# Optimization experiments

Measured on AMD Instinct MI355X. Metric: run time of the kernel, lower is better.

The kernel has to match this reference:

```python
"""Hybrid diffusion-backbone trunk over latent tokens with a context prefix.

Each layer is one post-normalised (DeepNorm) mixer sub-layer with adaLN modulation:
  u = x*(1+scale)+shift; one combined input projection feeds three parallel branches
  (A) grouped-query softmax attention with per-head RMS-normed q/k and 2-D axial rotary,
  (B) bidirectional multi-scale retention (chunkwise recurrent form),
  (C) bidirectional Mamba-2 SSD (grouped heads, centred depthwise conv on x/B/C, gated RMSNorm).
  Each branch has its own SiLU gate path, is projected to D_MODEL, merged by per-channel sigmoid
  gates computed from u, then passed through one output projection;
  x <- LayerNorm(alpha*x + gate*y).
Context tokens share all layer weights, are modulated by c_ctx, and read only context tokens;
latent tokens read all latent and all context tokens (recurrent scans start from the final context state).

Inputs: x (BATCH, SEQ, D_MODEL), c (BATCH, D_MODEL), ctx (BATCH, CTX_LEN, D_MODEL), c_ctx (D_MODEL,),
plus per-layer parameters stacked on a leading DEPTH axis.
Output: latent stream (BATCH, SEQ, D_MODEL).
"""
import jax, jax.numpy as jnp
from jax import lax
import numpy as np

D_MODEL = 2048
BATCH = 2
SEQ = 8192
DEPTH = 4

GRID_W = 64
CTX_LEN = 256

HEAD_DIM = 128
ATTN_HEADS = 8
ATTN_KV_HEADS = 2
ATTN_WIDTH = ATTN_HEADS * HEAD_DIM
ATTN_KV_WIDTH = ATTN_KV_HEADS * HEAD_DIM
Q_BLOCK = 128
ROPE_BASE = 10000.0

RET_HEADS = 4
RET_QK_DIM = 128
RET_V_DIM = 256
RET_QK_WIDTH = RET_HEADS * RET_QK_DIM
RET_V_WIDTH = RET_HEADS * RET_V_DIM

SSM_INNER = 1024
SSM_HEAD_DIM = 64
SSM_HEADS = SSM_INNER // SSM_HEAD_DIM
SSM_GROUPS = 2
SSM_HPG = SSM_HEADS // SSM_GROUPS
SSM_STATE = 128
SSM_CONV = 5
SSM_CONV_CH = SSM_INNER + 2 * SSM_GROUPS * SSM_STATE

CHUNK = 128
BRANCH_WIDTH = 1024
N_BRANCHES = 3

IN_SPLITS = (ATTN_WIDTH, ATTN_KV_WIDTH, ATTN_KV_WIDTH, ATTN_WIDTH,
             RET_QK_WIDTH, RET_QK_WIDTH, RET_V_WIDTH, RET_V_WIDTH,
             SSM_INNER, SSM_GROUPS * SSM_STATE, SSM_GROUPS * SSM_STATE,
             2 * SSM_HEADS, SSM_INNER,
             N_BRANCHES * D_MODEL)
IN_WIDTH = sum(IN_SPLITS)
IN_INDICES = [int(i) for i in np.cumsum(IN_SPLITS)[:-1]]

DEEPNORM_ALPHA = (2 * DEPTH) ** 0.25
DEEPNORM_BETA = (8 * DEPTH) ** -0.25
NORM_EPS = 1e-6


def _standardize(x):
    xf = x.astype(jnp.float32)
    mu = jnp.mean(xf, -1, keepdims=True)
    var = jnp.mean(jnp.square(xf - mu), -1, keepdims=True)
    return ((xf - mu) * lax.rsqrt(var + NORM_EPS)).astype(x.dtype)


def _layer_norm(x, g, b):
    return _standardize(x) * g + b


def _rms_normalize(x):
    xf = x.astype(jnp.float32)
    return (xf * lax.rsqrt(jnp.mean(xf * xf, -1, keepdims=True) + NORM_EPS)).astype(x.dtype)


def _axial_rope_tables(rows, dtype):
    row = jnp.repeat(jnp.arange(rows, dtype=jnp.float32), GRID_W)
    col = jnp.tile(jnp.arange(GRID_W, dtype=jnp.float32), rows)
    n_freq = HEAD_DIM // 4
    inv = ROPE_BASE ** (-jnp.arange(n_freq, dtype=jnp.float32) / n_freq)
    ang_r = row[:, None] * inv
    ang_c = col[:, None] * inv
    ang = jnp.concatenate([ang_r, ang_r, ang_c, ang_c], -1)
    return jnp.cos(ang).astype(dtype), jnp.sin(ang).astype(dtype)


def _apply_axial_rope(x, cos, sin):
    half = x.shape[-1] // 2
    quarter = half // 2
    def rot(z):
        return jnp.concatenate([-z[..., quarter:], z[..., :quarter]], -1)
    xrot = jnp.concatenate([rot(x[..., :half]), rot(x[..., half:])], -1)
    return x * cos[:, None, :] + xrot * sin[:, None, :]


def _dwconv(u, w, b):
    pad = (SSM_CONV - 1) // 2
    out = lax.conv_general_dilated(u, w[:, None, :], window_strides=(1,), padding=[(pad, pad)],
                                   dimension_numbers=('NWC', 'WIO', 'NWC'),
                                   feature_group_count=u.shape[-1])
    return out + b


def _attend_blocks(q, keys, vals):
    B, Lq, Hq, Dh = q.shape
    G = Hq // ATTN_KV_HEADS
    qb = q.reshape(B, Lq // Q_BLOCK, Q_BLOCK, ATTN_KV_HEADS, G, Dh).transpose(1, 0, 3, 4, 2, 5)
    scale = Dh ** -0.5
    def block(qblk):
        s = jnp.einsum('bhgqd,bkhd->bhgqk', qblk, keys).astype(jnp.float32) * scale
        p = jax.nn.softmax(s, axis=-1).astype(vals.dtype)
        return jnp.einsum('bhgqk,bkhd->bhgqd', p, vals)
    o = lax.map(block, qb)
    return o.transpose(1, 0, 4, 2, 3, 5).reshape(B, Lq, Hq * Dh)


def _chunked_scan(q, k, v, log_a, s0):
    '''Chunked linear recurrence h_t = exp(a_t) h_{t-1} + k_t^T v_t, y_t = q_t h_t.
    q, k (B, L, G, N); v (B, L, G, Hg, P); log_a (B, L, G, Hg) float32; s0 (B, G, Hg, N, P).'''
    B, L, G, N = q.shape
    nc = L // CHUNK
    def chunks(t):
        return jnp.moveaxis(t.reshape(B, nc, CHUNK, *t.shape[2:]), 1, 0)
    lower = jnp.tril(jnp.ones((CHUNK, CHUNK), dtype=bool))
    def body(state, inp):
        qc, kc, vc, ac = inp
        acum = jnp.cumsum(ac, axis=1)
        at = jnp.moveaxis(acum, 1, -1)
        diff = at[..., :, None] - at[..., None, :]
        decay = jnp.exp(jnp.where(lower, diff, -jnp.inf)).astype(vc.dtype)
        scores = jnp.einsum('bign,bjgn->bgij', qc, kc)
        y = jnp.einsum('bghij,bjghp->bighp', scores[:, :, None] * decay, vc)
        y = y + jnp.einsum('bign,bghnp->bighp', qc, state) * jnp.exp(acum)[..., None].astype(vc.dtype)
        last = acum[:, -1]
        w = jnp.exp(last[:, None] - acum).astype(vc.dtype)
        new = state * jnp.exp(last)[..., None, None].astype(state.dtype) \
            + jnp.einsum('bjgn,bjgh,bjghp->bghnp', kc, w, vc)
        return new, y
    s_final, ys = lax.scan(body, s0, (chunks(q), chunks(k), chunks(v), chunks(log_a)))
    y = jnp.moveaxis(ys, 0, 1).reshape(B, L, *v.shape[2:])
    return y, s_final


def _two_way(q, k, v_f, v_b, la_f, la_b, s0_f, s0_b):
    y_f, s_f = _chunked_scan(q, k, v_f, la_f, s0_f)
    fl = lambda t: jnp.flip(t, axis=1)
    y_b, s_b = _chunked_scan(fl(q), fl(k), fl(v_b), fl(la_b), s0_b)
    return y_f + fl(y_b), s_f, s_b


def _prepare(u, w_in, q_norm_w, k_norm_w, conv_w, conv_b, rope):
    B, L, _ = u.shape
    (aq, ak, av, ag, rq, rk, rv, rg, sx, sb, sc, sdt, sz, mg) = jnp.split(u @ w_in, IN_INDICES, axis=-1)
    aq = _rms_normalize(aq.reshape(B, L, ATTN_HEADS, HEAD_DIM)) * q_norm_w
    ak = _rms_normalize(ak.reshape(B, L, ATTN_KV_HEADS, HEAD_DIM)) * k_norm_w
    av = av.reshape(B, L, ATTN_KV_HEADS, HEAD_DIM)
    rq = rq.reshape(B, L, RET_HEADS, RET_QK_DIM)
    rk = rk.reshape(B, L, RET_HEADS, RET_QK_DIM) * (RET_QK_DIM ** -0.5)
    if rope is not None:
        cos, sin = rope
        aq, ak, rq, rk = (_apply_axial_rope(t, cos, sin) for t in (aq, ak, rq, rk))
    rv = rv.reshape(B, L, RET_HEADS, 1, RET_V_DIM)
    xbc = jax.nn.silu(_dwconv(jnp.concatenate([sx, sb, sc], -1), conv_w, conv_b))
    sx, sb, sc = jnp.split(xbc, [SSM_INNER, SSM_INNER + SSM_GROUPS * SSM_STATE], axis=-1)
    return {'aq': aq, 'ak': ak, 'av': av, 'ag': ag, 'rq': rq, 'rk': rk, 'rv': rv, 'rg': rg,
            'sx': sx, 'sb': sb, 'sc': sc, 'sdt': sdt, 'sz': sz, 'mg': mg}


def _retention(t, log_decay, s0_f, s0_b):
    B, L = t['rq'].shape[:2]
    la_f, la_b = (jnp.broadcast_to(log_decay[d].astype(jnp.float32)[:, None], (B, L, RET_HEADS, 1))
                  for d in range(2))
    return _two_way(t['rq'], t['rk'], t['rv'], t['rv'], la_f, la_b, s0_f, s0_b)


def _ssd(t, dt_bias, a_log, d_skip, s0_f, s0_b):
    B, L = t['sx'].shape[:2]
    x = t['sx'].reshape(B, L, SSM_GROUPS, SSM_HPG, SSM_HEAD_DIM)
    bm = t['sb'].reshape(B, L, SSM_GROUPS, SSM_STATE)
    cm = t['sc'].reshape(B, L, SSM_GROUPS, SSM_STATE)
    dt = jax.nn.softplus(t['sdt'].astype(jnp.float32).reshape(B, L, 2, SSM_HEADS)
                         + dt_bias.astype(jnp.float32))
    la = (dt * -jnp.exp(a_log.astype(jnp.float32))).reshape(B, L, 2, SSM_GROUPS, SSM_HPG)
    dt = dt.reshape(B, L, 2, SSM_GROUPS, SSM_HPG).astype(x.dtype)
    v_f = x * dt[:, :, 0, :, :, None]
    v_b = x * dt[:, :, 1, :, :, None]
    y, s_f, s_b = _two_way(cm, bm, v_f, v_b, la[:, :, 0], la[:, :, 1], s0_f, s0_b)
    y = y + d_skip.reshape(SSM_GROUPS, SSM_HPG, 1) * x
    return y, s_f, s_b


def _merge(t, attn, ret, ssm, ret_gn_w, ssm_norm_w, w_branch, w_out):
    B, L = attn.shape[:2]
    a = attn * jax.nn.silu(t['ag'])
    r = _standardize(ret.reshape(B, L, RET_HEADS, RET_V_DIM)).reshape(B, L, RET_V_WIDTH) \
        * ret_gn_w * jax.nn.silu(t['rg'])
    s = ssm.reshape(B, L, SSM_INNER) * jax.nn.silu(t['sz'])
    s = _rms_normalize(s.reshape(B, L, SSM_GROUPS, SSM_INNER // SSM_GROUPS)).reshape(B, L, SSM_INNER) * ssm_norm_w
    gates = jax.nn.sigmoid(t['mg'].reshape(B, L, N_BRANCHES, D_MODEL))
    merged = gates[:, :, 0] * (a @ w_branch[0]) + gates[:, :, 1] * (r @ w_branch[1]) \
        + gates[:, :, 2] * (s @ w_branch[2])
    return merged @ w_out


def _layer(x, xc, c, c_ctx, rope, ada_w, ada_b, w_in, q_norm_w, k_norm_w, ret_log_decay, ret_gn_w,
           conv_w, conv_b, dt_bias, a_log, d_skip, ssm_norm_w, w_branch, w_out, ln_g, ln_b, update_ctx):
    B = x.shape[0]
    shift, scale, gate = jnp.split(jax.nn.silu(c) @ ada_w + ada_b, 3, axis=-1)
    shift_c, scale_c, gate_c = jnp.split(jax.nn.silu(c_ctx) @ ada_w + ada_b, 3, axis=-1)
    u = x * (1 + scale[:, None]) + shift[:, None]
    uc = xc * (1 + scale_c) + shift_c
    t = _prepare(u, w_in, q_norm_w, k_norm_w, conv_w, conv_b, rope)
    tc = _prepare(uc, w_in, q_norm_w, k_norm_w, conv_w, conv_b, None)

    zr = jnp.zeros((B, RET_HEADS, 1, RET_QK_DIM, RET_V_DIM), x.dtype)
    zs = jnp.zeros((B, SSM_GROUPS, SSM_HPG, SSM_STATE, SSM_HEAD_DIM), x.dtype)
    ret_c, ret_sf, ret_sb = _retention(tc, ret_log_decay, zr, zr)
    ssm_c, ssm_sf, ssm_sb = _ssd(tc, dt_bias, a_log, d_skip, zs, zs)

    attn = _attend_blocks(t['aq'], jnp.concatenate([t['ak'], tc['ak']], axis=1),
                          jnp.concatenate([t['av'], tc['av']], axis=1))
    ret, _, _ = _retention(t, ret_log_decay, ret_sf, ret_sb)
    ssm, _, _ = _ssd(t, dt_bias, a_log, d_skip, ssm_sf, ssm_sb)
    y = _merge(t, attn, ret, ssm, ret_gn_w, ssm_norm_w, w_branch, w_out)
    x_new = _layer_norm(DEEPNORM_ALPHA * x + gate[:, None] * y, ln_g, ln_b)

    if update_ctx:
        attn_c = _attend_blocks(tc['aq'], tc['ak'], tc['av'])
        yc = _merge(tc, attn_c, ret_c, ssm_c, ret_gn_w, ssm_norm_w, w_branch, w_out)
        xc = _layer_norm(DEEPNORM_ALPHA * xc + gate_c * yc, ln_g, ln_b)
    return x_new, xc


def setup_inputs(seed: int = 0) -> dict:
    key = jax.random.key(seed)
    ks = jax.random.split(key, 24)
    f32 = jnp.float32
    def nrm(k, shape, s):
        return s * jax.random.normal(k, shape, f32)
    x = nrm(ks[0], (BATCH, SEQ, D_MODEL), 1.0)
    c = nrm(ks[1], (BATCH, D_MODEL), 1.0)
    ctx = nrm(ks[2], (BATCH, CTX_LEN, D_MODEL), 1.0)
    c_ctx = nrm(ks[3], (D_MODEL,), 1.0)
    ada_w = nrm(ks[4], (DEPTH, D_MODEL, 3 * D_MODEL), D_MODEL ** -0.5)
    ada_b = nrm(ks[5], (DEPTH, 3 * D_MODEL), 0.02)
    w_in = nrm(ks[6], (DEPTH, D_MODEL, IN_WIDTH), D_MODEL ** -0.5)
    attn_q_norm = 1.0 + nrm(ks[7], (DEPTH, HEAD_DIM), 0.02)
    attn_k_norm = 1.0 + nrm(ks[8], (DEPTH, HEAD_DIM), 0.02)
    base = jnp.log1p(-(2.0 ** (-5.0 - jnp.arange(RET_HEADS, dtype=f32))))
    ret_log_decay = base * (1.0 + nrm(ks[9], (DEPTH, 2, RET_HEADS), 0.05))
    ret_gn_w = 1.0 + nrm(ks[10], (DEPTH, RET_V_WIDTH), 0.02)
    ssm_conv_w = nrm(ks[11], (DEPTH, SSM_CONV, SSM_CONV_CH), SSM_CONV ** -0.5)
    ssm_conv_b = nrm(ks[12], (DEPTH, SSM_CONV_CH), 0.02)
    dt0 = jnp.exp(jax.random.uniform(ks[13], (DEPTH, 2, SSM_HEADS), f32, np.log(1e-3), np.log(1e-1)))
    ssm_dt_bias = dt0 + jnp.log(-jnp.expm1(-dt0))
    ssm_a_log = jnp.log(jax.random.uniform(ks[14], (DEPTH, 2, SSM_HEADS), f32, 1.0, 16.0))
    ssm_d = 1.0 + nrm(ks[15], (DEPTH, SSM_HEADS), 0.1)
    ssm_norm_w = 1.0 + nrm(ks[16], (DEPTH, SSM_INNER), 0.02)
    w_branch = nrm(ks[17], (DEPTH, N_BRANCHES, BRANCH_WIDTH, D_MODEL), DEEPNORM_BETA * BRANCH_WIDTH ** -0.5)
    w_out = nrm(ks[18], (DEPTH, D_MODEL, D_MODEL), DEEPNORM_BETA * D_MODEL ** -0.5)
    ln_g = 1.0 + nrm(ks[19], (DEPTH, D_MODEL), 0.02)
    ln_b = nrm(ks[20], (DEPTH, D_MODEL), 0.02)
    return {'x': x, 'c': c, 'ctx': ctx, 'c_ctx': c_ctx, 'ada_w': ada_w, 'ada_b': ada_b, 'w_in': w_in,
            'attn_q_norm': attn_q_norm, 'attn_k_norm': attn_k_norm, 'ret_log_decay': ret_log_decay,
            'ret_gn_w': ret_gn_w, 'ssm_conv_w': ssm_conv_w, 'ssm_conv_b': ssm_conv_b,
            'ssm_dt_bias': ssm_dt_bias, 'ssm_a_log': ssm_a_log, 'ssm_d': ssm_d, 'ssm_norm_w': ssm_norm_w,
            'w_branch': w_branch, 'w_out': w_out, 'ln_g': ln_g, 'ln_b': ln_b}


def reference(x, c, ctx, c_ctx, ada_w, ada_b, w_in, attn_q_norm, attn_k_norm, ret_log_decay, ret_gn_w,
              ssm_conv_w, ssm_conv_b, ssm_dt_bias, ssm_a_log, ssm_d, ssm_norm_w, w_branch, w_out,
              ln_g, ln_b):
    rows = x.shape[1] // GRID_W
    rope = _axial_rope_tables(rows, x.dtype)
    xc = ctx
    for l in range(DEPTH):
        x, xc = _layer(x, xc, c, c_ctx, rope, ada_w[l], ada_b[l], w_in[l], attn_q_norm[l], attn_k_norm[l],
                       ret_log_decay[l], ret_gn_w[l], ssm_conv_w[l], ssm_conv_b[l], ssm_dt_bias[l],
                       ssm_a_log[l], ssm_d[l], ssm_norm_w[l], w_branch[l], w_out[l], ln_g[l], ln_b[l],
                       l < DEPTH - 1)
    return x
```

## Files before the change

### kernel.hip

```cpp
#include <hip/hip_runtime.h>
#include <hip/hip_bf16.h>
#include <hip/hip_cooperative_groups.h>
#include <cstdio>
#include <cstdint>
namespace cg = cooperative_groups;

typedef unsigned short bf16_t;
typedef short bf16x8 __attribute__((ext_vector_type(8)));
typedef short s16x4 __attribute__((ext_vector_type(4)));
typedef float f32x4 __attribute__((ext_vector_type(4)));
typedef unsigned u32x4 __attribute__((ext_vector_type(4)));
typedef unsigned u32x2 __attribute__((ext_vector_type(2)));

constexpr int NBATCH = 2, LSEQ = 8192, CTXL = 256, LT = LSEQ + CTXL  , MROWS = NBATCH * LT  , DM = 2048, DEPTH = 4;
constexpr int INW = 14368, NTC = 14592  ;
constexpr int C_AQ = 0, C_AK = 1024, C_AV = 1280, C_AG = 1536, C_RQ = 2560, C_RK = 3072, C_RV = 3584, C_RG = 4608, C_SX = 5632, C_SZ = 7168, C_MG = 8192, C_DT = 14336;
constexpr int XBCW = 1536, NCH = 66  ;
constexpr float NEPS = 1e-6f, DN_ALPHA = 1.6817928305074290f  ;
#ifndef REP_INPROJ
#define REP_INPROJ 1
#endif
#ifndef REP_ATTN
#define REP_ATTN 1
#endif
#ifndef REP_SOUT
#define REP_SOUT 1
#endif
#ifndef REP_G23
#define REP_G23 1
#endif
#ifndef REP_SYNC
#define REP_SYNC 0
#endif
#ifndef REP_LN
#define REP_LN 1
#endif
constexpr int LDS_BYTES = 152 * 1024 + 256;

constexpr size_t al256(size_t x) { return (x + 255) / 256 * 256; }
constexpr size_t SZ_WIN = (size_t)NTC * DM * 2, SZ_WBR = (size_t)3 * DM * 1024 * 2, SZ_WOUT = (size_t)DM * DM * 2;
constexpr size_t WS_WIN = 0;
constexpr size_t WS_WBR = WS_WIN + DEPTH * SZ_WIN;
constexpr size_t WS_WOUT = WS_WBR + DEPTH * SZ_WBR;
constexpr size_t WS_T = WS_WOUT + DEPTH * SZ_WOUT;
constexpr size_t WS_XBC = WS_T + (size_t)MROWS * NTC * 2;
constexpr size_t WS_U = WS_XBC + (size_t)MROWS * XBCW * 2;
constexpr size_t WS_XR = WS_U + (size_t)MROWS * DM * 2;
constexpr size_t WS_BR = WS_XR + (size_t)MROWS * DM * 4;
constexpr size_t WS_MG = WS_BR + (size_t)3 * MROWS * 1024 * 2;
constexpr size_t WS_KC = WS_MG + (size_t)MROWS * DM * 2;
constexpr size_t WS_VC = WS_KC + (size_t)NBATCH * 2 * LT * 128 * 2;
constexpr size_t WS_ST = WS_VC + (size_t)NBATCH * 2 * LT * 128 * 2;
constexpr size_t WS_DT = WS_ST + (size_t)NBATCH * NCH * 32 * 2 * 8192 * 2;
constexpr size_t WS_CT = WS_DT + (size_t)MROWS * 32 * 4;
constexpr size_t WS_ADAP = al256(WS_CT + (size_t)NBATCH * NCH * 32 * 2 * 4);
constexpr size_t WS_MOD = WS_ADAP + (size_t)16 * DEPTH * 3 * 6144 * 4;
constexpr size_t WS_ROPE = WS_MOD + (size_t)DEPTH * 3 * 6144 * 4;
constexpr size_t WS_SSQ = WS_ROPE + (size_t)128 * 32 * 2 * 4;
constexpr size_t WS_BAR = al256(WS_SSQ + (size_t)MROWS * 4 * 4);
constexpr size_t WS_END = WS_BAR + 16384;

struct Params {
    const float *x, *c, *ctx, *c_ctx, *ada_w, *ada_b, *w_in, *qn, *kn, *rld, *rgn, *cw, *cb, *dtb, *alog, *dsk, *snw, *wbr, *wout, *lng, *lnb;
    float* out; unsigned char* ws;
};

__device__ __forceinline__ float bf2f(bf16_t v) { return __uint_as_float(((unsigned)v) << 16); }
__device__ __forceinline__ float bflo(unsigned w) { return __uint_as_float(w << 16); }
__device__ __forceinline__ float bfhi(unsigned w) { return __uint_as_float(w & 0xffff0000u); }
__device__ __forceinline__ unsigned cvt_pk(float lo, float hi) { unsigned r; asm volatile("v_cvt_pk_bf16_f32 %0, %1, %2" : "=v"(r) : "v"(lo), "v"(hi)); return r; }
__device__ __forceinline__ bf16_t f2bf(float f) { return (bf16_t)(cvt_pk(f, 0.f) & 0xffffu); }
__device__ __forceinline__ float silu_f(float x) { return x / (1.f + __expf(-x)); }
__device__ __forceinline__ bf16x8 pack8(const float* v) { u32x4 w = {cvt_pk(v[0], v[1]), cvt_pk(v[2], v[3]), cvt_pk(v[4], v[5]), cvt_pk(v[6], v[7])}; return *reinterpret_cast<bf16x8*>(&w); }
__device__ __forceinline__ void unpack8(bf16x8 x, float* v) { u32x4 w = *reinterpret_cast<u32x4*>(&x);
    v[0] = bflo(w.x); v[1] = bfhi(w.x); v[2] = bflo(w.y); v[3] = bfhi(w.y); v[4] = bflo(w.z); v[5] = bfhi(w.z); v[6] = bflo(w.w); v[7] = bfhi(w.w); }
__device__ __forceinline__ float wave_sum(float v) {
#pragma unroll
    for (int o = 32; o >= 1; o >>= 1) v += __shfl_xor(v, o);
    return v; }
__device__ __forceinline__ int tid_() { int t = threadIdx.x; asm volatile("" : "+v"(t)); return t; }

namespace pg8 {
#define PG8_LAS __attribute__((address_space(3)))
constexpr int BM = 256, BK = 64, HALF = 128, HTB = HALF * BK * 2  , STAGE_BYTES = 8 * HTB;
__device__ __forceinline__ int lds_byte(int r, int c) { const int st = (r >> 4) * 2 + (c >> 5), rr = r & 15, cc = c & 31, ob = rr * 64 + cc * 2; return st * 1024 + (ob ^ (((ob >> 9) & 1) << 5)); }
__device__ __forceinline__ void stage_rc(int b, int& R, int& C) { const int st = b / 1024, sb = b % 1024, swz = sb ^ (((sb >> 9) & 1) << 5); R = (st >> 1) * 16 + swz / 64; C = (st & 1) * 32 + (swz % 64) / 2; }
__device__ __forceinline__ int perm32(int rho) { const int n = rho >> 4, i = rho & 15; return 8 * (i >> 2) + 4 * n + (i & 3); }
struct Unit { int pm, pn, seg; };
struct Gemm { const bf16_t* A; const bf16_t* Bt; int K, ld; size_t segA, segB, half; };

struct StaticOrder {
    int nM, nN, nwg, G, c;
    __device__ void init(int nM_, int nN_, int G_, int c_) { nM = nM_; nN = nN_; nwg = nM * nN; G = G_; c = c_; }
    __device__ bool next(int i, Unit& u) const {
        const long L = (long)i * G + c; if (L >= nwg) return false;
        int wgid = (int)L; { const int q = nwg / 8, r = nwg % 8, xcd = wgid % 8, off = wgid / 8; wgid = (xcd < r ? xcd * (q + 1) : r * (q + 1) + (xcd - r) * q) + off; }
        const int nig = 8 * nN, gid = wgid / nig, fm = gid * 8, gsz = (nM - fm) < 8 ? (nM - fm) : 8;
        u.pm = fm + ((wgid % nig) % gsz); u.pn = (wgid % nig) / gsz; u.seg = 0; return true;
    }
};
struct TileSegOrder {
    int ntiles, nseg, G, c, skipctx;
    __device__ void init(int nMt, int nseg_, int G_, int c_, int skipctx_) { ntiles = nMt * 8; nseg = nseg_; G = G_; c = c_; skipctx = skipctx_; }
    __device__ bool next(int i, Unit& u) const {
        const int ir = i / nseg; const long t = (long)ir * G + c; if (t >= ntiles) return false;
        int pm = (int)t / 8; if (skipctx && pm >= 32) pm += 1;
        u.pm = pm; u.pn = (int)t % 8; u.seg = i % nseg; return true;
    }
};

struct EpiT {
    static constexpr bool PERM = true;
    bf16_t* O;
    __device__ __forceinline__ bool operator()(f32x4 (&acc)[2][2][4][2], const Unit& u, int wr, int wc, int fr, int fq) const {
        const int row0 = u.pm * BM + wr * 64 + fr, col0 = u.pn * BM + wc * 32 + 8 * fq;
#pragma unroll
        for (int ai = 0; ai < 2; ++ai)
#pragma unroll
            for (int m = 0; m < 4; ++m) { bf16_t* rowp = O + (size_t)(row0 + ai * HALF + m * 16) * NTC + col0;
#pragma unroll
                for (int bj = 0; bj < 2; ++bj) { const f32x4 v0 = acc[ai][bj][m][0], v1 = acc[ai][bj][m][1];
                    u32x4 w; w.x = cvt_pk(v0[0], v0[1]); w.y = cvt_pk(v0[2], v0[3]); w.z = cvt_pk(v1[0], v1[1]); w.w = cvt_pk(v1[2], v1[3]);
                    *(u32x4*)(rowp + bj * HALF) = w; } }
        return true;
    }
};
struct EpiGate {
    static constexpr bool PERM = true;
    const bf16_t* T; bf16_t* O; const float* SSQ;
    __device__ __forceinline__ bool operator()(f32x4 (&acc)[2][2][4][2], const Unit& u, int wr, int wc, int fr, int fq) const {
        const int seg = u.seg;
        if (seg == 0 || seg == 2) return false;
        const int row0 = u.pm * BM + wr * 64 + fr, col0 = u.pn * BM + wc * 32 + 8 * fq;
#pragma unroll
        for (int ai = 0; ai < 2; ++ai)
#pragma unroll
            for (int m = 0; m < 4; ++m) { const int row = row0 + ai * HALF + m * 16; const bf16_t* gp = T + (size_t)row * NTC + C_MG + col0;
                const f32x4 sq = *(const f32x4*)(SSQ + (size_t)row * 4);
                const float rho0 = rsqrtf((sq[0] + sq[1]) * (1.f / 512.f) + NEPS), rho1 = rsqrtf((sq[2] + sq[3]) * (1.f / 512.f) + NEPS);
#pragma unroll
                for (int bj = 0; bj < 2; ++bj) {
                    float f[8];
                    if (seg == 1) { float x[8], y[8]; unpack8(*(const bf16x8*)(gp + bj * HALF), x); unpack8(*(const bf16x8*)(gp + DM + bj * HALF), y);
#pragma unroll
                        for (int e = 0; e < 8; ++e) f[e] = (1.f + __expf(-y[e])) / (1.f + __expf(-x[e]));
                    } else if (seg == 3) { float x[8], y[8]; unpack8(*(const bf16x8*)(gp + DM + bj * HALF), x); unpack8(*(const bf16x8*)(gp + 2 * DM + bj * HALF), y);
                        const float ir = 1.f / rho0;
#pragma unroll
                        for (int e = 0; e < 8; ++e) f[e] = ir * (1.f + __expf(-y[e])) / (1.f + __expf(-x[e]));
                    } else if (seg == 4) { const float q = rho0 / rho1;
#pragma unroll
                        for (int e = 0; e < 8; ++e) f[e] = q;
                    } else { float x[8]; unpack8(*(const bf16x8*)(gp + 2 * DM + bj * HALF), x);
#pragma unroll
                        for (int e = 0; e < 8; ++e) f[e] = rho1 / (1.f + __expf(-x[e]));
                    }
                    f32x4 v0 = acc[ai][bj][m][0], v1 = acc[ai][bj][m][1];
#pragma unroll
                    for (int e = 0; e < 4; ++e) { v0[e] *= f[e]; v1[e] *= f[4 + e]; }
                    acc[ai][bj][m][0] = v0; acc[ai][bj][m][1] = v1;
                    if (seg == 5) { u32x4 w; w.x = cvt_pk(v0[0], v0[1]); w.y = cvt_pk(v0[2], v0[3]); w.z = cvt_pk(v1[0], v1[1]); w.w = cvt_pk(v1[2], v1[3]);
                        *(u32x4*)(O + (size_t)row * DM + col0 + bj * HALF) = w; }
                } }
        return seg == 5;
    }
};
struct EpiOut {
    static constexpr bool PERM = false;
    const float* XR; const float* gate; float* V;
    __device__ __forceinline__ bool operator()(f32x4 (&acc)[2][2][4][2], const Unit& u, int wr, int wc, int fr, int fq) const {
        const int row0 = u.pm * BM + wr * 64 + fr, col0 = u.pn * BM + wc * 32 + 4 * fq;
        const int set = (u.pm % 33 == 32) ? 2 : u.pm / 33;
        const float* gp = gate + set * 6144 + col0;
        f32x4 gv[2][2];
#pragma unroll
        for (int bj = 0; bj < 2; ++bj)
#pragma unroll
            for (int n = 0; n < 2; ++n) gv[bj][n] = *(const f32x4*)(gp + bj * HALF + n * 16);
#pragma unroll
        for (int ai = 0; ai < 2; ++ai)
#pragma unroll
            for (int m = 0; m < 4; ++m) { const size_t ro = (size_t)(row0 + ai * HALF + m * 16) * DM + col0;
#pragma unroll
                for (int bj = 0; bj < 2; ++bj)
#pragma unroll
                    for (int n = 0; n < 2; ++n) { const f32x4 xv = *(const f32x4*)(XR + ro + bj * HALF + n * 16);
                        *(f32x4*)(V + ro + bj * HALF + n * 16) = xv * DN_ALPHA + gv[bj][n] * acc[ai][bj][m][n]; } }
        return true;
    }
};

template <class Epi, class Sched>
__device__ __forceinline__ void gemm_phase(PG8_LAS unsigned char* lds, const Gemm g, const Sched& S, const Epi& E) {
    const int tid = tid_(), wid = __builtin_amdgcn_readfirstlane(tid >> 6), lane = tid & 63, wr = wid >> 2, wc = wid & 3, fr = lane & 15, fq = lane >> 4;
    const int K = g.K, nt = K / BK;
    unsigned voffA[2], voffB[2];
#pragma unroll
    for (int i = 0; i < 2; ++i) { int R, C; stage_rc(tid * 16 + i * 8192, R, C); const int Rb = Epi::PERM ? ((R & ~31) + perm32(R & 31)) : R;
        voffA[i] = (unsigned)(R * g.ld + C) * 2u; voffB[i] = (unsigned)(Rb * g.ld + C) * 2u; }
    const size_t kstep = (size_t)(BK * 2);
    const size_t hstep = (size_t)HALF * g.ld * 2;
    const size_t tstep = 2 * hstep;
    const unsigned ldsw = (unsigned)wid * 1024u;
    const int aoff = lds_byte(wr * 64 + fr, fq * 8), boff = lds_byte(wc * 32 + fr, fq * 8);
#define PG8_SA(b, h) (((b) * 2 + (h)) * HTB)
#define PG8_SB(b, h) ((4 + (b) * 2 + (h)) * HTB)
#define PG8_STAGE(bufoff, gbase, voff) do { _Pragma("unroll") for (int _i = 0; _i < 2; ++_i) \
        __builtin_amdgcn_global_load_lds((const unsigned*)((const char*)(gbase) + (voff)[_i]), (PG8_LAS unsigned*)(lds + (bufoff) + ldsw + _i * 8192), 16, 0, 0); } while (0)
#define PG8_LDA(dst, b, h) do { _Pragma("unroll") for (int m = 0; m < 4; ++m) _Pragma("unroll") for (int k = 0; k < 2; ++k) dst[m][k] = *(const PG8_LAS bf16x8*)(lds + PG8_SA(b, h) + aoff + m * 2048 + k * 1024); } while (0)
#define PG8_LDB(dst, b, h) do { _Pragma("unroll") for (int n = 0; n < 2; ++n) _Pragma("unroll") for (int k = 0; k < 2; ++k) dst[n][k] = *(const PG8_LAS bf16x8*)(lds + PG8_SB(b, h) + boff + n * 2048 + k * 1024); } while (0)
#define PG8_MMA(ai, bj, At, Bt) do { __builtin_amdgcn_s_setprio(1); _Pragma("unroll") for (int m = 0; m < 4; ++m) _Pragma("unroll") for (int n = 0; n < 2; ++n) _Pragma("unroll") for (int k = 0; k < 2; ++k) \
        acc[ai][bj][m][n] = __builtin_amdgcn_mfma_f32_16x16x32_bf16(Bt[n][k], At[m][k], acc[ai][bj][m][n], 0, 0, 0); __builtin_amdgcn_s_setprio(0); } while (0)
#define PG8_WAIT_V(n) asm volatile("s_waitcnt vmcnt(" #n ")" ::: "memory")
#define PG8_WAIT_L(n) asm volatile("s_waitcnt lgkmcnt(" #n ")" ::: "memory")
#define PG8_BAR __builtin_amdgcn_s_barrier()
#define PG8_SCHED __builtin_amdgcn_sched_barrier(0)
    Unit cur, nxt; int ui = 0;
    if (!S.next(0, cur)) return;
    f32x4 acc[2][2][4][2];
#pragma unroll
    for (int a = 0; a < 2; ++a)
#pragma unroll
        for (int b = 0; b < 2; ++b)
#pragma unroll
            for (int m = 0; m < 4; ++m)
#pragma unroll
                for (int n = 0; n < 2; ++n) acc[a][b][m][n] = (f32x4){0.f, 0.f, 0.f, 0.f};
    bf16x8 At[4][2], B0[2][2], B1[2][2];
    const char* cA = (const char*)g.A + (size_t)cur.pm * tstep + (size_t)(cur.seg >> 1) * g.segA + (size_t)(cur.seg & 1) * g.half; const char* cB = (const char*)g.Bt + (size_t)cur.pn * tstep + (size_t)(cur.seg >> 1) * g.segB + (size_t)(cur.seg & 1) * g.half;
    PG8_STAGE(PG8_SB(0, 0), cB, voffB); PG8_STAGE(PG8_SA(0, 0), cA, voffA); PG8_STAGE(PG8_SB(0, 1), cB + hstep, voffB); PG8_STAGE(PG8_SA(0, 1), cA + hstep, voffA);
    if (wr == 1) PG8_BAR;
    PG8_WAIT_V(4); PG8_BAR;
    PG8_STAGE(PG8_SB(1, 0), cB + kstep, voffB); PG8_STAGE(PG8_SA(1, 0), cA + kstep, voffA); PG8_STAGE(PG8_SB(1, 1), cB + hstep + kstep, voffB);
    PG8_WAIT_V(6); PG8_BAR;
    for (;;) {
        const bool has_next = S.next(ui + 1, nxt);
        const char* nA = has_next ? (const char*)g.A + (size_t)nxt.pm * tstep + (size_t)(nxt.seg >> 1) * g.segA + (size_t)(nxt.seg & 1) * g.half : cA; const char* nB = has_next ? (const char*)g.Bt + (size_t)nxt.pn * tstep + (size_t)(nxt.seg >> 1) * g.segB + (size_t)(nxt.seg & 1) * g.half : cB;
        for (int t = 0; t < nt; t += 2) {
            const bool last = (t == nt - 2);
            const char* a1 = cA + (size_t)(t + 1) * kstep;
            const char* a2 = last ? nA : cA + (size_t)(t + 2) * kstep; const char* b2 = last ? nB : cB + (size_t)(t + 2) * kstep;
            const char* a3 = a2 + kstep; const char* b3 = b2 + kstep;

            PG8_LDB(B0, 0, 0); PG8_SCHED; PG8_LDA(At, 0, 0); PG8_STAGE(PG8_SA(1, 1), a1 + hstep, voffA);
            PG8_WAIT_L(8); PG8_BAR; PG8_WAIT_L(0); PG8_MMA(0, 0, At, B0); PG8_BAR; PG8_SCHED;
            PG8_LDB(B1, 0, 1); PG8_STAGE(PG8_SB(0, 0), b2, voffB);
            PG8_BAR; PG8_WAIT_L(0); PG8_MMA(0, 1, At, B1); PG8_BAR;
            PG8_LDA(At, 0, 1); PG8_STAGE(PG8_SA(0, 0), a2, voffA);
            PG8_BAR; PG8_WAIT_L(0); PG8_MMA(1, 0, At, B0); PG8_BAR; PG8_SCHED;
            PG8_STAGE(PG8_SB(0, 1), b2 + hstep, voffB);
            PG8_WAIT_V(6); PG8_BAR; PG8_MMA(1, 1, At, B1); PG8_BAR;
            PG8_LDB(B0, 1, 0); PG8_SCHED; PG8_LDA(At, 1, 0); PG8_STAGE(PG8_SA(0, 1), a2 + hstep, voffA);
            PG8_WAIT_L(8); PG8_BAR; PG8_WAIT_L(0); PG8_MMA(0, 0, At, B0); PG8_BAR; PG8_SCHED;
            PG8_LDB(B1, 1, 1); PG8_STAGE(PG8_SB(1, 0), b3, voffB);
            PG8_BAR; PG8_WAIT_L(0); PG8_MMA(0, 1, At, B1); PG8_BAR;
            PG8_LDA(At, 1, 1); PG8_STAGE(PG8_SA(1, 0), a3, voffA);
            PG8_BAR; PG8_WAIT_L(0); PG8_MMA(1, 0, At, B0); PG8_BAR; PG8_SCHED;
            PG8_STAGE(PG8_SB(1, 1), b3 + hstep, voffB);
            PG8_WAIT_V(6); PG8_BAR; PG8_MMA(1, 1, At, B1); PG8_BAR;
        }
        const bool rst = E(acc, cur, wr, wc, fr, fq);
        if (!has_next) break;
        if (rst) {
#pragma unroll
        for (int a = 0; a < 2; ++a)
#pragma unroll
            for (int b = 0; b < 2; ++b)
#pragma unroll
                for (int m = 0; m < 4; ++m)
#pragma unroll
                    for (int n = 0; n < 2; ++n) acc[a][b][m][n] = (f32x4){0.f, 0.f, 0.f, 0.f};
        }
        cur = nxt; cA = nA; cB = nB; ++ui;
    }
    PG8_WAIT_V(0);
    if (wr == 0) PG8_BAR;
    PG8_BAR;
#undef PG8_SA
#undef PG8_SB
#undef PG8_STAGE
#undef PG8_LDA
#undef PG8_LDB
#undef PG8_MMA
#undef PG8_WAIT_V
#undef PG8_WAIT_L
#undef PG8_BAR
#undef PG8_SCHED
}
}

namespace att {
using bf16 = __hip_bfloat16;
constexpr int D = 128, NW = 8, QBLK = 32, KVBLK = 64;
constexpr float SCALE = 0.088388347648318440f;
constexpr float THR = 8.f;
constexpr int SDEPTH = 2;
constexpr int LDQ = NTC, LDK = 128, LDO = 1024;
constexpr size_t SHM_V = KVBLK * D * 2, SHM_K = KVBLK * D * 2, SHM_ATTN = 2 * SHM_V + 2 * SHM_K + NW * 64 * 4;
using bf16x8 = __attribute__((ext_vector_type(8))) short;
using s16x4  = __attribute__((ext_vector_type(4))) short;
using f32x16 = __attribute__((ext_vector_type(16))) float;
using f32x8  = __attribute__((ext_vector_type(8))) float;
using u32x4  = __attribute__((ext_vector_type(4))) unsigned;
#define KSWZ(row, colB) ((row) * 256 + ((colB) ^ (((row) & 7) << 4)))
#define SBAR() __builtin_amdgcn_sched_barrier(0)
__device__ __forceinline__ int crow(int r, int hi) { return (r & 3) + 8 * (r >> 2) + 4 * hi; }
__device__ __forceinline__ unsigned cvtpk(float lo, float hi) {
  unsigned r; asm volatile("v_cvt_pk_bf16_f32 %0, %1, %2" : "=v"(r) : "v"(lo), "v"(hi)); return r;
}
template <typename TIn> struct Stage;
template <> struct Stage<bf16>  { using T = bf16x8;
  __device__ static __forceinline__ T ld8(const bf16* p) { return *reinterpret_cast<const bf16x8*>(p); }
  __device__ static __forceinline__ bf16x8 tobf(T x) { return x; } };
template <> struct Stage<float> { using T = f32x8;
  __device__ static __forceinline__ T ld8(const float* p) { return *reinterpret_cast<const f32x8*>(p); }
  __device__ static __forceinline__ bf16x8 tobf(T x) {
    u32x4 w = {cvtpk(x[0], x[1]), cvtpk(x[2], x[3]), cvtpk(x[4], x[5]), cvtpk(x[6], x[7])}; return *reinterpret_cast<bf16x8*>(&w); } };

__device__ __forceinline__ void partialSM(f32x16& p0, f32x16& p1, float& m_reg, float& mn, float& alpha) {
  constexpr float C = SCALE * 1.4426950408889634f;
  float pmax = p0[0]; for (int r = 1; r < 16; ++r) pmax = fmaxf(pmax, p0[r]); for (int r = 0; r < 16; ++r) pmax = fmaxf(pmax, p1[r]);
  { auto rr = __builtin_amdgcn_permlane32_swap(__float_as_uint(pmax), __float_as_uint(pmax), false, false);
    pmax = fmaxf(__uint_as_float(rr[0]), __uint_as_float(rr[1])); }
  if (__builtin_expect(__all(pmax - m_reg <= THR / SCALE), 1)) { mn = m_reg; alpha = 1.f; }
  else { mn = fmaxf(m_reg, pmax); alpha = __builtin_amdgcn_exp2f((m_reg - mn) * C); m_reg = mn; }
  float mnC = -mn * C;
  for (int r = 0; r < 16; ++r) p0[r] = fmaf(p0[r], C, mnC); for (int r = 0; r < 16; ++r) p1[r] = fmaf(p1[r], C, mnC);
  for (int r = 0; r < 16; ++r) p0[r] = __builtin_amdgcn_exp2f(p0[r]);
}
__device__ __forceinline__ void finishSM(f32x16& p0, f32x16& p1, float alpha, float& l_reg, bf16x8& pa0, bf16x8& pa1, bf16x8& pa2, bf16x8& pa3) {
  for (int r = 0; r < 16; ++r) p1[r] = __builtin_amdgcn_exp2f(p1[r]);
  float ps = 0; for (int r = 0; r < 16; ++r) ps += p0[r]; for (int r = 0; r < 16; ++r) ps += p1[r];
  { auto rr = __builtin_amdgcn_permlane32_swap(__float_as_uint(ps), __float_as_uint(ps), false, false);
    ps = __uint_as_float(rr[0]) + __uint_as_float(rr[1]); }
  l_reg = l_reg * alpha + ps;
#define PK4(P, BASE, OUT) do { unsigned a0 = cvtpk(P[BASE + 0], P[BASE + 1]), a1 = cvtpk(P[BASE + 2], P[BASE + 3]);   \
    unsigned b0 = cvtpk(P[BASE + 4], P[BASE + 5]), b1 = cvtpk(P[BASE + 6], P[BASE + 7]);                              \
    auto r0 = __builtin_amdgcn_permlane32_swap(a0, b0, false, false); auto r1 = __builtin_amdgcn_permlane32_swap(a1, b1, false, false); \
    u32x4 w = {r0[0], r1[0], r0[1], r1[1]}; OUT = *reinterpret_cast<bf16x8*>(&w); } while (0)
  PK4(p0, 0, pa0); PK4(p0, 8, pa1); PK4(p1, 0, pa2); PK4(p1, 8, pa3);
#undef PK4
}
__device__ __forceinline__ void qkt(f32x16& p0, f32x16& p1, const bf16* Ks, const bf16x8* qr, int r32, int hi) {
  p0 = f32x16{}; p1 = f32x16{};
  for (int d0 = 0; d0 < 8; ++d0) { int cb = (d0 * 16 + hi * 8) * 2;
    bf16x8 b0 = *reinterpret_cast<const bf16x8*>((const char*)Ks + KSWZ(r32, cb));
    bf16x8 b1 = *reinterpret_cast<const bf16x8*>((const char*)Ks + KSWZ(32 + r32, cb));
    p0 = __builtin_amdgcn_mfma_f32_32x32x16_bf16(b0, qr[d0], p0, 0, 0, 0);
    p1 = __builtin_amdgcn_mfma_f32_32x32x16_bf16(b1, qr[d0], p1, 0, 0, 0); }
}
__device__ __forceinline__ int v_st(int k, int c) { const int kk = (k & ~0xC) | ((k & 4) << 1) | ((k & 8) >> 1); return ((kk >> 3) * 4 + (c >> 5)) * 512 + ((kk & 7) * 32 + (c & 31)) * 2; }
__device__ __forceinline__ int v_rd_base(int lane) { return ((lane & 3) << 3) | (((lane >> 2) & 3) << 6) | (((lane >> 4) & 1) << 5) | (((lane >> 5) & 1) << 8); }
constexpr int v_rd_off(int d0, int ks, int half) { return d0 * 512 + ks * 4096 + half * 2048; }
template <int OFF> __device__ __forceinline__ s16x4 tr_read(int vb) {
  s16x4 r; asm volatile("ds_read_b64_tr_b16 %0, %1 offset:%2" : "=&v"(r) : "v"(vb), "i"(OFF) : "memory"); return r;
}
template <int D0> __device__ __forceinline__ void pv_one(f32x16& od, int vb, bf16x8 pa0, bf16x8 pa1, bf16x8 pa2, bf16x8 pa3) {
  const s16x4 l0 = tr_read<v_rd_off(D0, 0, 0)>(vb), h0 = tr_read<v_rd_off(D0, 0, 1)>(vb), l1 = tr_read<v_rd_off(D0, 1, 0)>(vb), h1 = tr_read<v_rd_off(D0, 1, 1)>(vb);
  const s16x4 l2 = tr_read<v_rd_off(D0, 2, 0)>(vb), h2 = tr_read<v_rd_off(D0, 2, 1)>(vb), l3 = tr_read<v_rd_off(D0, 3, 0)>(vb), h3 = tr_read<v_rd_off(D0, 3, 1)>(vb);
  asm volatile("s_waitcnt lgkmcnt(0)" ::: "memory"); SBAR();
#define PK(L, H) (bf16x8){L[0], L[1], L[2], L[3], H[0], H[1], H[2], H[3]}
  od = __builtin_amdgcn_mfma_f32_32x32x16_bf16(pa0, PK(l0, h0), od, 0, 0, 0);
  od = __builtin_amdgcn_mfma_f32_32x32x16_bf16(pa1, PK(l1, h1), od, 0, 0, 0);
  od = __builtin_amdgcn_mfma_f32_32x32x16_bf16(pa2, PK(l2, h2), od, 0, 0, 0);
  od = __builtin_amdgcn_mfma_f32_32x32x16_bf16(pa3, PK(l3, h3), od, 0, 0, 0);
#undef PK
}
__device__ __forceinline__ void pv_d0(f32x16* o, int vb, bf16x8 pa0, bf16x8 pa1, bf16x8 pa2, bf16x8 pa3) {
  pv_one<0>(o[0], vb, pa0, pa1, pa2, pa3); pv_one<1>(o[1], vb, pa0, pa1, pa2, pa3); pv_one<2>(o[2], vb, pa0, pa1, pa2, pa3); pv_one<3>(o[3], vb, pa0, pa1, pa2, pa3);
}

template <typename TQ>
__device__ __forceinline__ void attn_dense_body(const TQ* __restrict__ Qb, const bf16* __restrict__ Kh, const bf16* __restrict__ Vh,
                                                unsigned short* __restrict__ Ob, const unsigned short* __restrict__ Gb, int seq, char* lds) {
  using St = Stage<bf16>; using SQ = Stage<TQ>;
  const int tid = tid_(), wid = __builtin_amdgcn_readfirstlane(tid >> 6), lane = tid & 63, r32 = lane & 31, hi = lane >> 5;
  bf16* V_lds = (bf16*)lds; bf16* K_lds = (bf16*)(lds + 2 * SHM_V);
  float* ws = (float*)(lds + 2 * SHM_V + 2 * SHM_K) + wid * 64; float* li_l = ws; float* al_l = ws + 32;
  float m_reg = -1e30f, l_reg = 0; f32x16 o[4] = {}; bf16x8 qr[8];
  const TQ* Qw = Qb + (long)(wid * QBLK + r32) * LDQ + hi * 8;
#pragma unroll
  for (int d0 = 0; d0 < 8; ++d0) qr[d0] = SQ::tobf(SQ::ld8(Qw + d0 * 16));
  const int sr = tid >> 4, sc = (tid & 15) * 8, vst0 = v_st(sr, sc), vst1 = v_st(32 + sr, sc);
  const int vb0 = (int)(uintptr_t)V_lds + v_rd_base(lane);
  struct { typename St::T vs0, vs1, ks0, ks1; } sr_[SDEPTH];
#define SLOAD(i, k0) do { sr_[i].vs0 = St::ld8(&Vh[(long)((k0) + sr) * LDK + sc]); sr_[i].vs1 = St::ld8(&Vh[(long)((k0) + 32 + sr) * LDK + sc]); \
    sr_[i].ks0 = St::ld8(&Kh[(long)((k0) + sr) * LDK + sc]); sr_[i].ks1 = St::ld8(&Kh[(long)((k0) + 32 + sr) * LDK + sc]); } while (0)
#define SWRITE(b, i) do { *(bf16x8*)((char*)V_lds + (b) * SHM_V + vst0) = St::tobf(sr_[i].vs0);          \
    *(bf16x8*)((char*)V_lds + (b) * SHM_V + vst1) = St::tobf(sr_[i].vs1); int kc = sc * 2;               \
    *(bf16x8*)((char*)K_lds + (b) * SHM_K + KSWZ(sr, kc)) = St::tobf(sr_[i].ks0);                       \
    *(bf16x8*)((char*)K_lds + (b) * SHM_K + KSWZ(32 + sr, kc)) = St::tobf(sr_[i].ks1); } while (0)
#define SWAIT() do { if constexpr (SDEPTH == 2) asm volatile("s_waitcnt vmcnt(4)" ::: "memory"); else asm volatile("s_waitcnt vmcnt(0)" ::: "memory"); } while (0)
#define RESC(a) do { if (__any((a) < 1.f)) { if (hi == 0) al_l[r32] = (a); asm volatile("s_waitcnt lgkmcnt(0)" ::: "memory"); \
    for (int d = 0; d < 4; ++d) for (int r = 0; r < 16; ++r) o[d][r] *= al_l[crow(r, hi)]; } } while (0)
  f32x16 pA0, pA1, pB0, pB1; float mnA, mnB, alA, alB; bf16x8 pa0, pa1, pa2, pa3; const int NT = seq / KVBLK;
  constexpr int SE = 0, SO = SDEPTH - 1;
  SLOAD(SE, 0); asm volatile("s_waitcnt vmcnt(0)" ::: "memory"); SWRITE(0, SE); __syncthreads();
  qkt(pA0, pA1, K_lds, qr, r32, hi); partialSM(pA0, pA1, m_reg, mnA, alA);
  SLOAD(SO, KVBLK); if constexpr (SDEPTH == 2) { if (2 < NT) SLOAD(SE, 2 * KVBLK); }
  SWAIT(); SWRITE(1, SO); __syncthreads();
  for (int j = 1; j + 1 < NT; j += 2) {
    SBAR(); qkt(pB0, pB1, (bf16*)((char*)K_lds + SHM_K), qr, r32, hi);
    finishSM(pA0, pA1, alA, l_reg, pa0, pa1, pa2, pa3); SBAR();
    SLOAD(SO, (j + SDEPTH) * KVBLK); SBAR();
    pv_d0(o, vb0, pa0, pa1, pa2, pa3); partialSM(pB0, pB1, m_reg, mnB, alB);
    __syncthreads(); SWAIT(); SWRITE(0, SE);
    RESC(alB); __syncthreads();
    SBAR(); qkt(pA0, pA1, K_lds, qr, r32, hi);
    finishSM(pB0, pB1, alB, l_reg, pa0, pa1, pa2, pa3); SBAR();
    if (SDEPTH == 1 || j + 3 < NT) SLOAD(SE, (j + 1 + SDEPTH) * KVBLK); SBAR();
    pv_d0(o, vb0 + (int)SHM_V, pa0, pa1, pa2, pa3); partialSM(pA0, pA1, m_reg, mnA, alA);
    __syncthreads(); SWAIT(); SWRITE(1, SO);
    RESC(alA); __syncthreads();
  }
  SBAR(); qkt(pB0, pB1, (bf16*)((char*)K_lds + SHM_K), qr, r32, hi);
  finishSM(pA0, pA1, alA, l_reg, pa0, pa1, pa2, pa3); SBAR();
  pv_d0(o, vb0, pa0, pa1, pa2, pa3); partialSM(pB0, pB1, m_reg, mnB, alB);
  __syncthreads(); RESC(alB);
  finishSM(pB0, pB1, alB, l_reg, pa0, pa1, pa2, pa3); SBAR();
  pv_d0(o, vb0 + (int)SHM_V, pa0, pa1, pa2, pa3);
  if (hi == 0) li_l[r32] = l_reg; asm volatile("s_waitcnt lgkmcnt(0)" ::: "memory");
  float rli[16];
#pragma unroll
  for (int r = 0; r < 16; ++r) rli[r] = __builtin_amdgcn_rcpf(li_l[crow(r, hi)]);
  unsigned short* Ow = Ob + (long)(wid * QBLK) * LDO; const unsigned short* Gw = Gb + (long)(wid * QBLK) * LDQ;
#pragma unroll
  for (int r = 0; r < 16; ++r) { int orow = crow(r, hi);
#pragma unroll
    for (int d0 = 0; d0 < 4; ++d0) { const float gx = __uint_as_float(((unsigned)Gw[(long)orow * LDQ + d0 * 32 + r32]) << 16);
      const float val = o[d0][r] * rli[r] * (gx / (1.f + __expf(-gx)));
      Ow[(long)orow * LDO + d0 * 32 + r32] = (unsigned short)(cvtpk(val, 0.f) & 0xffffu); } }
#undef SLOAD
#undef SWRITE
#undef SWAIT
#undef RESC
}
}

#define XB_TMO      128
#define XB_XCNT(j)  (256  + 64 * (j))
#define XB_XSUB(j)  (1280 + 64 * (j))
#define XB_XGEN(j)  (2304 + 64 * (j))
#define XB_TOP      3328
#define XB_TOPGEN   3392
#define XCD_BAR_WORDS 3456
#define XB_SPIN_CAP (1u << 18)
#define XLAS __attribute__((address_space(3)))

__device__ __forceinline__ unsigned xb_ld(unsigned* p)              { return __hip_atomic_load(p, __ATOMIC_RELAXED, __HIP_MEMORY_SCOPE_AGENT); }
__device__ __forceinline__ unsigned xb_add(unsigned* p, unsigned v) { return __hip_atomic_fetch_add(p, v, __ATOMIC_RELAXED, __HIP_MEMORY_SCOPE_AGENT); }
__device__ __forceinline__ unsigned xb_xcc_id() { return (unsigned)__builtin_amdgcn_s_getreg((3 << 11) | 20) & 0xFu; }
#define XB_SPIN(cond, bar) do { unsigned _sp = 0; while (cond) { __builtin_amdgcn_s_sleep(1); \
    if ((++_sp & 255u) == 0u) { if (xb_ld(&(bar)[XB_TMO])) break; if (_sp > XB_SPIN_CAP) { atomicAdd(&(bar)[XB_TMO], 1u); break; } } } } while (0)

struct XcdBarrier {
    unsigned* bar; unsigned x;
    volatile XLAS unsigned* st;
};

__device__ __forceinline__ XcdBarrier xcd_barrier_post(unsigned* bar, volatile XLAS unsigned* st) {
    XcdBarrier b; b.bar = bar; b.x = xb_xcc_id(); b.st = st;
    if (tid_() == 0) (void)xb_add(&bar[XB_XCNT(b.x)], 1u);
    return b;
}
__device__ __forceinline__ void xcd_barrier_complete(unsigned* bar, unsigned x, unsigned& nloc, unsigned& nx) {
    const unsigned G = gridDim.x * gridDim.y * gridDim.z;
    unsigned sum, cnt, mine, sp = 0u;
    for (;;) {
        sum = 0u; cnt = 0u; mine = 0u;
#pragma unroll
        for (unsigned j = 0; j < 16; ++j) { const unsigned c = xb_ld(&bar[XB_XCNT(j)]); sum += c; cnt += (c > 0u) ? 1u : 0u; mine = (j == x) ? c : mine; }
        if (sum == G) break;
        __builtin_amdgcn_s_sleep(1);
        if ((++sp & 255u) == 0u) { if (xb_ld(&bar[XB_TMO])) break; if (sp > XB_SPIN_CAP) { atomicAdd(&bar[XB_TMO], 1u); break; } }
    }
    nloc = mine > 0u ? mine : 1u; nx = cnt > 0u ? cnt : 1u;
}

__device__ __forceinline__ void xcd_barrier(const XcdBarrier& b) {
    asm volatile("s_waitcnt vmcnt(0)" ::: "memory");
    __syncthreads();
    if (tid_() == 0) {
        unsigned* bar = b.bar;
        __builtin_amdgcn_s_waitcnt(0);
        unsigned nloc = b.st[0], nx = b.st[1];
        if (nloc == 0u) { xcd_barrier_complete(bar, b.x, nloc, nx); b.st[0] = nloc; b.st[1] = nx; }
        const unsigned old = xb_add(&bar[XB_XSUB(b.x)], 1u);
        const unsigned gen = old / nloc;
        if (old + 1u == (gen + 1u) * nloc) {
            __builtin_amdgcn_fence(__ATOMIC_RELEASE, "agent");
            asm volatile("s_waitcnt vmcnt(0)" ::: "memory");
            const unsigned og = xb_add(&bar[XB_TOP], 1u);
            const unsigned tg = og / nx;
            if (og + 1u == (tg + 1u) * nx) xb_add(&bar[XB_TOPGEN], 1u);
            else XB_SPIN(xb_ld(&bar[XB_TOPGEN]) == tg, bar);
            __builtin_amdgcn_fence(__ATOMIC_ACQUIRE, "agent");
            xb_add(&bar[XB_XGEN(b.x)], 1u);
            asm volatile("s_waitcnt vmcnt(0)" ::: "memory");
        } else {
            XB_SPIN(xb_ld(&bar[XB_XGEN(b.x)]) == gen, bar);
            __builtin_amdgcn_fence(__ATOMIC_ACQUIRE, "agent");
            asm volatile("s_waitcnt vmcnt(0)" ::: "memory");
        }
    }
    __syncthreads();
}


__device__ __forceinline__ s16x4 tr_rd(unsigned addr) { s16x4 r; asm volatile("ds_read_b64_tr_b16 %0, %1" : "=&v"(r) : "v"(addr) : "memory"); return r; }
#define LGKM0() do { asm volatile("s_waitcnt lgkmcnt(0)" ::: "memory"); __builtin_amdgcn_sched_barrier(0); } while (0)
#define MK8(L, H) (bf16x8){L[0], L[1], L[2], L[3], H[0], H[1], H[2], H[3]}
#define MFMA16(a, b, c) __builtin_amdgcn_mfma_f32_16x16x32_bf16(a, b, c, 0, 0, 0)

__constant__ double ROPE_INV[32] = {1.0, 0.7498942093324559, 0.5623413251903491, 0.4216965034285822, 0.31622776601683794, 0.23713737056616552, 0.1778279410038923, 0.1333521432163324,
    0.1, 0.07498942093324558, 0.05623413251903491, 0.042169650342858224, 0.03162277660168379, 0.023713737056616554, 0.01778279410038923, 0.01333521432163324,
    0.01, 0.007498942093324558, 0.005623413251903491, 0.004216965034285823, 0.0031622776601683794, 0.0023713737056616554, 0.0017782794100389228, 0.001333521432163324,
    0.001, 0.0007498942093324559, 0.0005623413251903491, 0.00042169650342858224, 0.00031622776601683794, 0.00023713737056616554, 0.00017782794100389227, 0.0001333521432163324};

__device__ __forceinline__ int win_src_col(int n) { return n < 7168 ? n : (n < 14336 ? n + 32 : (n < 14368 ? n - 7168 : -1)); }

__device__ __forceinline__ void tr_tile(const float* __restrict__ W, int ldw, bool isin, bf16_t* __restrict__ WT, int K, int n0, int k0, float* tile, const float* __restrict__ rowscale) {
    const int tid = tid_();
    { const int kl = tid >> 3, n8 = (tid & 7) * 8; const int sn = isin ? win_src_col(n0 + n8) : n0 + n8;
      f32x4 a = {0.f, 0.f, 0.f, 0.f}, b = a;
      if (sn >= 0) { const float* sp = W + (size_t)(k0 + kl) * ldw + sn; a = *(const f32x4*)sp; b = *(const f32x4*)(sp + 4); }
      if (rowscale) { const float rs = rowscale[k0 + kl]; a *= rs; b *= rs; }
      float* tp = tile + kl * 65 + n8;
      tp[0] = a[0]; tp[1] = a[1]; tp[2] = a[2]; tp[3] = a[3]; tp[4] = b[0]; tp[5] = b[1]; tp[6] = b[2]; tp[7] = b[3]; }
    __syncthreads();
    { const int nl = tid >> 3, k8 = (tid & 7) * 8; float v[8];
#pragma unroll
      for (int e = 0; e < 8; ++e) v[e] = tile[(k8 + e) * 65 + nl];
      *(bf16x8*)(WT + (size_t)(n0 + nl) * K + k0 + k8) = pack8(v); }
    __syncthreads();
}

__device__ void phase0(const Params& p, unsigned char* smem) {
    float* tile = (float*)smem;
    const int G = gridDim.x, tid = tid_();
    bf16_t* WIN = (bf16_t*)(p.ws + WS_WIN); bf16_t* WBR = (bf16_t*)(p.ws + WS_WBR); bf16_t* WOUT = (bf16_t*)(p.ws + WS_WOUT);
    constexpr int PER_L = 7296 + 1536 + 1024, NTR = DEPTH * PER_L;
    for (int it = blockIdx.x; it < NTR; it += G) {
        const int l = it / PER_L, r = it % PER_L;
        if (r < 7296) { const int nt = r % 228, kt = r / 228;
            tr_tile(p.w_in + (size_t)l * DM * INW, INW, true, WIN + (size_t)l * NTC * DM, DM, nt * 64, kt * 64, tile, nullptr);
        } else if (r < 7296 + 1536) { const int r2 = r - 7296, br = r2 / 512, r3 = r2 % 512, nt = r3 % 32, kt = r3 / 32;
            tr_tile(p.wbr + (size_t)(l * 3 + br) * 1024 * DM, DM, false, WBR + (size_t)(l * 3 + br) * DM * 1024, 1024, nt * 64, kt * 64, tile, br == 1 ? p.rgn + l * 1024 : br == 2 ? p.snw + l * 1024 : nullptr);
        } else { const int r2 = r - 8832, nt = r2 % 32, kt = r2 / 32;
            tr_tile(p.wout + (size_t)l * DM * DM, DM, false, WOUT + (size_t)l * DM * DM, DM, nt * 64, kt * 64, tile, nullptr);
        }
    }
    float* ADAP = (float*)(p.ws + WS_ADAP);
    for (int ia = blockIdx.x; ia < DEPTH * 192; ia += G) {
        const int l = ia / 192, r = ia % 192, cch = r % 12, ks = r / 12;
        __syncthreads();
        if (tid < 384) { const int s = tid >> 7, i = tid & 127; const float cv = s < 2 ? p.c[s * DM + ks * 128 + i] : p.c_ctx[ks * 128 + i]; tile[tid] = silu_f(cv); }
        __syncthreads();
        const int col = cch * 512 + tid; const float* wp = p.ada_w + ((size_t)l * DM + ks * 128) * 6144 + col;
        float a0 = 0.f, a1 = 0.f, a2 = 0.f;
#pragma unroll 8
        for (int kk = 0; kk < 128; ++kk) { const float w = wp[(size_t)kk * 6144]; a0 += tile[kk] * w; a1 += tile[128 + kk] * w; a2 += tile[256 + kk] * w; }
        float* op = ADAP + ((size_t)(ks * DEPTH + l) * 3) * 6144 + col;
        op[0] = a0; op[6144] = a1; op[2 * 6144] = a2;
    }
    float* ROPE = (float*)(p.ws + WS_ROPE);
    for (int ir = blockIdx.x; ir < 8; ir += G) {
        const int idx = ir * 512 + tid, pos = idx >> 5, f = idx & 31;
        const double ang = (double)pos * ROPE_INV[f];
        const double kq = rint(ang * 0.63661977236758134308);
        double rr = fma(-kq, 1.5707963267948966192, ang); rr = fma(-kq, 6.123233995736766036e-17, rr);
        const double r2 = rr * rr;
        double sn = 1.0 / 6227020800.0; sn = sn * r2 - 1.0 / 39916800.0; sn = sn * r2 + 1.0 / 362880.0; sn = sn * r2 - 1.0 / 5040.0; sn = sn * r2 + 1.0 / 120.0; sn = sn * r2 - 1.0 / 6.0; sn = sn * r2 + 1.0; sn *= rr;
        double cs = -1.0 / 87178291200.0; cs = cs * r2 + 1.0 / 479001600.0; cs = cs * r2 - 1.0 / 3628800.0; cs = cs * r2 + 1.0 / 40320.0; cs = cs * r2 - 1.0 / 720.0; cs = cs * r2 + 1.0 / 24.0; cs = cs * r2 - 0.5; cs = cs * r2 + 1.0;
        const int q = ((int)kq) & 3;
        const double c_ = (q == 0) ? cs : (q == 1) ? -sn : (q == 2) ? -cs : sn;
        const double s_ = (q == 0) ? sn : (q == 1) ? cs : (q == 2) ? -sn : -cs;
        ROPE[idx * 2] = (float)c_; ROPE[idx * 2 + 1] = (float)s_;
    }
}

__device__ void phase0b(const Params& p) {
    const float* ADAP = (const float*)(p.ws + WS_ADAP); float* MOD = (float*)(p.ws + WS_MOD);
    for (int idx = blockIdx.x * 512 + tid_(); idx < DEPTH * 3 * 6144; idx += gridDim.x * 512) {
        const int l = idx / 18432, s = (idx / 6144) % 3, col = idx % 6144;
        float a = p.ada_b[l * 6144 + col];
#pragma unroll
        for (int ks = 0; ks < 16; ++ks) a += ADAP[((size_t)(ks * DEPTH + l) * 3 + s) * 6144 + col];
        MOD[idx] = a;
    }
}

__device__ void phase0c(const Params& p) {
    const float* MOD = (const float*)(p.ws + WS_MOD); float* XR = (float*)(p.ws + WS_XR); bf16_t* U = (bf16_t*)(p.ws + WS_U);
    const int wid = tid_() >> 6, lane = tid_() & 63;
    for (int r = blockIdx.x * 8 + wid; r < MROWS; r += gridDim.x * 8) {
        const int b = r / LT, t = r % LT;
        const float* src = t < LSEQ ? p.x + ((size_t)b * LSEQ + t) * DM : p.ctx + ((size_t)b * CTXL + (t - LSEQ)) * DM;
        const float* md = MOD + (t < LSEQ ? b : 2) * 6144;
#pragma unroll
        for (int i = 0; i < 8; ++i) { const int col = (i * 64 + lane) * 4;
            const f32x4 v = *(const f32x4*)(src + col), sh = *(const f32x4*)(md + col), sc = *(const f32x4*)(md + 2048 + col);
            *(f32x4*)(XR + (size_t)r * DM + col) = v;
            const f32x4 u = v * (sc + 1.f) + sh;
            u32x2 w; w.x = cvt_pk(u[0], u[1]); w.y = cvt_pk(u[2], u[3]); *(u32x2*)(U + (size_t)r * DM + col) = w; }
    }
}

__device__ void phase_ln(const Params& p, int l) {
    const float* MOD = (const float*)(p.ws + WS_MOD); float* XR = (float*)(p.ws + WS_XR); bf16_t* U = (bf16_t*)(p.ws + WS_U); const float* VB = (const float*)(p.ws + WS_T);
    const float* g = p.lng + l * DM; const float* bb = p.lnb + l * DM;
    const bool last = (l == DEPTH - 1);
    const int wid = tid_() >> 6, lane = tid_() & 63;
    for (int r = blockIdx.x * 8 + wid; r < MROWS; r += gridDim.x * 8) {
        const int b = r / LT, t = r % LT;
        if (last && t >= LSEQ) continue;
        f32x4 v[8]; float s = 0.f;
#pragma unroll
        for (int i = 0; i < 8; ++i) { v[i] = *(const f32x4*)(VB + (size_t)r * DM + (i * 64 + lane) * 4); s += (v[i][0] + v[i][1]) + (v[i][2] + v[i][3]); }
        const float mu = wave_sum(s) * (1.f / DM); float q = 0.f;
#pragma unroll
        for (int i = 0; i < 8; ++i) { const f32x4 d = v[i] - mu; q += (d[0] * d[0] + d[1] * d[1]) + (d[2] * d[2] + d[3] * d[3]); }
        const float rstd = rsqrtf(wave_sum(q) * (1.f / DM) + NEPS);
        const float* md = MOD + ((size_t)((last ? l : l + 1) * 3) + (t < LSEQ ? b : 2)) * 6144;
#pragma unroll
        for (int i = 0; i < 8; ++i) { const int col = (i * 64 + lane) * 4;
            const f32x4 y = (v[i] - mu) * rstd * *(const f32x4*)(g + col) + *(const f32x4*)(bb + col);
            if (last) { *(f32x4*)(p.out + ((size_t)b * LSEQ + t) * DM + col) = y; }
            else { *(f32x4*)(XR + (size_t)r * DM + col) = y;
                const f32x4 u = y * (*(const f32x4*)(md + 2048 + col) + 1.f) + *(const f32x4*)(md + col);
                u32x2 w; w.x = cvt_pk(u[0], u[1]); w.y = cvt_pk(u[2], u[3]); *(u32x2*)(U + (size_t)r * DM + col) = w; } }
    }
}

__device__ void phase_prep(const Params& p, int l) {
    bf16_t* T = (bf16_t*)(p.ws + WS_T); bf16_t* XBC = (bf16_t*)(p.ws + WS_XBC); bf16_t* KC = (bf16_t*)(p.ws + WS_KC); bf16_t* VC = (bf16_t*)(p.ws + WS_VC);
    float* DT = (float*)(p.ws + WS_DT); const float* ROPE = (const float*)(p.ws + WS_ROPE);
    const int tid = tid_(), wid = tid >> 6, lane = tid & 63, G = gridDim.x;
    {
        const float qw0 = p.qn[l * 128 + 2 * lane], qw1 = p.qn[l * 128 + 2 * lane + 1], kw0 = p.kn[l * 128 + 2 * lane], kw1 = p.kn[l * 128 + 2 * lane + 1];
        const float dtb = p.dtb[l * 32 + (lane & 31)];
        const float sgn = (lane & 16) ? 1.f : -1.f;
        for (int r = blockIdx.x * 8 + wid; r < MROWS; r += G * 8) {
            const int b = r / LT, t = r % LT;
            float c0 = 1.f, s0 = 0.f, c1 = 1.f, s1 = 0.f;
            if (t < LSEQ) { const int pos = lane < 32 ? (t >> 6) : (t & 63); const int f0 = (2 * lane) & 31;
                const f32x4 cs = *(const f32x4*)(ROPE + (pos * 32 + f0) * 2); c0 = cs[0]; s0 = cs[1]; c1 = cs[2]; s1 = cs[3]; }
            bf16_t* Tr = T + (size_t)r * NTC;
#pragma unroll
            for (int hh = 0; hh < 20; ++hh) {
                const int col = hh < 8 ? C_AQ + hh * 128 : hh < 10 ? C_AK + (hh - 8) * 128 : hh < 14 ? C_RQ + (hh - 10) * 128 : hh < 18 ? C_RK + (hh - 14) * 128 : C_AV + (hh - 18) * 128;
                const unsigned w = *(const unsigned*)(Tr + col + 2 * lane);
                if (hh >= 18) { *(unsigned*)(VC + ((size_t)(b * 2 + (hh - 18)) * LT + t) * 128 + 2 * lane) = w; continue; }
                float y0 = bflo(w), y1 = bfhi(w);
                if (hh < 10) { const float ss = wave_sum(y0 * y0 + y1 * y1); const float rs = rsqrtf(ss * (1.f / 128.f) + NEPS);
                    y0 *= rs * (hh < 8 ? qw0 : kw0); y1 *= rs * (hh < 8 ? qw1 : kw1); }
                if (hh >= 14) { y0 *= 0.08838834764831845f; y1 *= 0.08838834764831845f; }
                const float p0 = __shfl_xor(y0, 16), p1 = __shfl_xor(y1, 16);
                const unsigned ow = cvt_pk(y0 * c0 + sgn * p0 * s0, y1 * c1 + sgn * p1 * s1);
                if (hh >= 8 && hh < 10) *(unsigned*)(KC + ((size_t)(b * 2 + (hh - 8)) * LT + t) * 128 + 2 * lane) = ow;
                else *(unsigned*)(Tr + col + 2 * lane) = ow;
            }
            if (lane < 32) { const float xv = bf2f(Tr[C_DT + lane]) + dtb; DT[(size_t)r * 32 + lane] = xv > 20.f ? xv : log1pf(__expf(xv)); }
        }
    }
    {
        const float* cw = p.cw + (size_t)l * 5 * XBCW; const float* cb = p.cb + (size_t)l * XBCW;
        for (int unit = blockIdx.x * 512 + tid; unit < (MROWS / 16) * 192; unit += G * 512) {
            const int range = unit / 192, ch = (unit % 192) * 8, r0 = range * 16, t0 = r0 % LT;
            const int seq_lo = r0 - t0 + (t0 < LSEQ ? 0 : LSEQ), seq_hi = seq_lo + (t0 < LSEQ ? LSEQ : CTXL);
            float w[5][8], bias[8];
#pragma unroll
            for (int k = 0; k < 5; ++k) { const f32x4 a = *(const f32x4*)(cw + k * XBCW + ch), bq = *(const f32x4*)(cw + k * XBCW + ch + 4);
                w[k][0] = a[0]; w[k][1] = a[1]; w[k][2] = a[2]; w[k][3] = a[3]; w[k][4] = bq[0]; w[k][5] = bq[1]; w[k][6] = bq[2]; w[k][7] = bq[3]; }
            { const f32x4 a = *(const f32x4*)(cb + ch), bq = *(const f32x4*)(cb + ch + 4);
                bias[0] = a[0]; bias[1] = a[1]; bias[2] = a[2]; bias[3] = a[3]; bias[4] = bq[0]; bias[5] = bq[1]; bias[6] = bq[2]; bias[7] = bq[3]; }
            bf16x8 win[20];
#pragma unroll
            for (int i = 0; i < 20; ++i) { const int rr = r0 - 2 + i; bf16x8 z = {0, 0, 0, 0, 0, 0, 0, 0};
                win[i] = (rr >= seq_lo && rr < seq_hi) ? *(const bf16x8*)(T + (size_t)rr * NTC + C_SX + ch) : z; }
#pragma unroll
            for (int i = 0; i < 16; ++i) { float acc[8];
#pragma unroll
                for (int e = 0; e < 8; ++e) acc[e] = bias[e];
#pragma unroll
                for (int k = 0; k < 5; ++k) { float xv[8]; unpack8(win[i + k], xv);
#pragma unroll
                    for (int e = 0; e < 8; ++e) acc[e] += w[k][e] * xv[e]; }
#pragma unroll
                for (int e = 0; e < 8; ++e) acc[e] = silu_f(acc[e]);
                *(bf16x8*)(XBC + (size_t)(r0 + i) * XBCW + ch) = pack8(acc); }
        }
    }
}

__device__ __forceinline__ void scan_prologue(const Params& p, int l, int kind, int r0, int vw, int wid, int lane, float* arrA, float* arrD, float& tot0, float& tot1) {
    const float* DT = (const float*)(p.ws + WS_DT);
#pragma unroll
    for (int d = 0; d < 2; ++d) {
        float la0, la1, d0v = 1.f, d1v = 1.f;
        if (kind < 2) { const int h = 2 * kind + (vw >> 2); la0 = la1 = p.rld[(l * 2 + d) * 4 + h]; }
        else { const int hh = (kind - 2) * 8 + vw; const float A = -__expf(p.alog[(l * 2 + d) * 16 + hh]);
            d0v = DT[(size_t)(r0 + 2 * lane) * 32 + d * 16 + hh]; d1v = DT[(size_t)(r0 + 2 * lane + 1) * 32 + d * 16 + hh]; la0 = A * d0v; la1 = A * d1v; }
        float inc = la0 + la1;
#pragma unroll
        for (int off = 1; off < 64; off <<= 1) { const float tv = __shfl_up(inc, off); if (lane >= off) inc += tv; }
        const float tot = __shfl(inc, 63);
        const float pi1 = inc, pi0 = inc - la1;
        float a0, a1; if (d == 0) { a0 = pi0; a1 = pi1; } else { a0 = tot - pi0 + la0; a1 = tot - pi1 + la1; }
        float* A_ = arrA + (d * 8 + wid) * 128; A_[2 * lane] = a0; A_[2 * lane + 1] = a1;
        float* D_ = arrD + (d * 8 + wid) * 128; D_[2 * lane] = d0v; D_[2 * lane + 1] = d1v;
        if (d == 0) tot0 = tot; else tot1 = tot;
    }
}

__device__ void scan_local_item(const Params& p, int l, int item, unsigned char* smem) {
    const bf16_t* T = (const bf16_t*)(p.ws + WS_T); const bf16_t* XBC = (const bf16_t*)(p.ws + WS_XBC); bf16_t* ST = (bf16_t*)(p.ws + WS_ST); float* CT = (float*)(p.ws + WS_CT);
    const int tid = tid_(), wid = __builtin_amdgcn_readfirstlane(tid >> 6), lane = tid & 63, li = lane & 15, quad = lane >> 4;
    const int ph = item & 1, kind = (item >> 1) & 3, bc = item >> 3, b = bc / NCH, cc = bc % NCH, r0 = b * LT + cc * 128, sub = kind & 1; const bool isret = kind < 2;
    constexpr int KS_STR = 272, XS_STR = 528;
    unsigned char* Ks = smem; unsigned char* Xs = smem + 34816; float* arrA = (float*)(smem + 102400); float* arrD = (float*)(smem + 110592);
    const int vw = 4 * ph + (wid >> 1), pt0 = 2 * (wid & 1);
    __syncthreads();
    for (int q = tid; q < 2048; q += 512) { const int row = q >> 4, c8 = (q & 15) * 8;
        const bf16_t* src = isret ? T + (size_t)(r0 + row) * NTC + C_RK + (2 * sub + ph) * 128 + c8 : XBC + (size_t)(r0 + row) * XBCW + 1024 + sub * 128 + c8;
        *(bf16x8*)(Ks + row * KS_STR + c8 * 2) = *(const bf16x8*)src; }
    for (int q = tid; q < 4096; q += 512) { const int row = q >> 5, c8 = (q & 31) * 8;
        const bf16_t* src = isret ? T + (size_t)(r0 + row) * NTC + C_RV + sub * 512 + ph * 256 + c8 : XBC + (size_t)(r0 + row) * XBCW + sub * 512 + ph * 256 + c8;
        *(bf16x8*)(Xs + row * XS_STR + c8 * 2) = *(const bf16x8*)src; }
    float tot0, tot1; scan_prologue(p, l, kind, r0, vw, wid, lane, arrA, arrD, tot0, tot1);
    const int vh = (isret ? 0 : 16) + 8 * sub + vw;
    if (lane == 0 && (wid & 1) == 0) { CT[((size_t)(b * NCH + cc) * 32 + vh) * 2] = tot0; CT[((size_t)(b * NCH + cc) * 32 + vh) * 2 + 1] = tot1; }
#pragma unroll
    for (int d = 0; d < 2; ++d) { float* A_ = arrA + (d * 8 + wid) * 128; float* D_ = arrD + (d * 8 + wid) * 128; const float tt = d ? tot1 : tot0;
        D_[lane] = __expf(tt - A_[lane]) * D_[lane]; D_[lane + 64] = __expf(tt - A_[lane + 64]) * D_[lane + 64]; }
    __syncthreads();
    const unsigned ksb = (unsigned)(uintptr_t)Ks, xsb = (unsigned)(uintptr_t)Xs;
    const int trq = li >> 2, trp = li & 3;
#pragma unroll 1
    for (int d = 0; d < 2; ++d) {
        f32x4 acc[2][8];
#pragma unroll
        for (int a = 0; a < 2; ++a)
#pragma unroll
            for (int n = 0; n < 8; ++n) acc[a][n] = (f32x4){0.f, 0.f, 0.f, 0.f};
#pragma unroll 1
        for (int ks = 0; ks < 4; ++ks) {
            const int j0 = 32 * ks;
            const float* cfp = arrD + (d * 8 + wid) * 128 + j0 + 8 * quad;
            const f32x4 cfa = *(const f32x4*)cfp, cfb = *(const f32x4*)(cfp + 4);
            s16x4 xl[2], xh[2], kl[8], kh[8];
#pragma unroll
            for (int pt = 0; pt < 2; ++pt) { const unsigned ad = xsb + (j0 + 8 * quad + trq) * XS_STR + ((wid >> 1) * 64 + 16 * (pt0 + pt) + 4 * trp) * 2; xl[pt] = tr_rd(ad); xh[pt] = tr_rd(ad + 4 * XS_STR); }
#pragma unroll
            for (int nt = 0; nt < 8; ++nt) { const unsigned ad = ksb + (j0 + 8 * quad + trq) * KS_STR + (16 * nt + 4 * trp) * 2; kl[nt] = tr_rd(ad); kh[nt] = tr_rd(ad + 4 * KS_STR); }
            LGKM0();
            bf16x8 af[2];
#pragma unroll
            for (int pt = 0; pt < 2; ++pt) { float v[8]; unpack8(MK8(xl[pt], xh[pt]), v);
                v[0] *= cfa[0]; v[1] *= cfa[1]; v[2] *= cfa[2]; v[3] *= cfa[3]; v[4] *= cfb[0]; v[5] *= cfb[1]; v[6] *= cfb[2]; v[7] *= cfb[3]; af[pt] = pack8(v); }
#pragma unroll
            for (int nt = 0; nt < 8; ++nt) { const bf16x8 bfg = MK8(kl[nt], kh[nt]);
#pragma unroll
                for (int pt = 0; pt < 2; ++pt) acc[pt][nt] = MFMA16(af[pt], bfg, acc[pt][nt]); }
        }
        bf16_t* sp = ST + (((size_t)(b * NCH + cc) * 32 + vh) * 2 + d) * 8192 + (size_t)(16 * pt0 + 4 * quad) * 128 + li;
#pragma unroll
        for (int pt = 0; pt < 2; ++pt)
#pragma unroll
            for (int r = 0; r < 4; ++r) { bf16_t* rp = sp + (16 * pt + r) * 128;
#pragma unroll
                for (int nt = 0; nt < 8; ++nt) rp[16 * nt] = f2bf(acc[pt][nt][r]); }
    }
}

__device__ void phase_scan(const Params& p) {
    bf16_t* ST = (bf16_t*)(p.ws + WS_ST); const float* CT = (const float*)(p.ws + WS_CT);
    constexpr size_t CSTR = (size_t)32 * 2 * 8192;
    for (int v = blockIdx.x * 512 + tid_(); v < NBATCH * 32 * 2 * 1024; v += gridDim.x * 512) {
        const int e8 = v & 1023, chain = v >> 10, b = chain >> 6, vh = (chain >> 1) & 31, d = chain & 1;
        bf16_t* base = ST + (((size_t)b * NCH * 32 + vh) * 2 + d) * 8192 + e8 * 8;
        const float* cbase = CT + ((size_t)b * NCH * 32 + vh) * 2 + d;
        float state[8];
#pragma unroll
        for (int e = 0; e < 8; ++e) state[e] = 0.f;
#pragma unroll 1
        for (int s0 = 0; s0 < NCH; s0 += 6) {
            bf16x8 loc[6]; float dec[6]; int ccs[6];
#pragma unroll
            for (int k = 0; k < 6; ++k) { const int s = s0 + k; const int cc = d == 0 ? (s < 2 ? 64 + s : s - 2) : (s == 0 ? 65 : s == 1 ? 64 : 65 - s);
                ccs[k] = cc; loc[k] = *(const bf16x8*)(base + cc * CSTR); dec[k] = cbase[(size_t)cc * 64]; }
#pragma unroll
            for (int k = 0; k < 6; ++k) { *(bf16x8*)(base + ccs[k] * CSTR) = pack8(state); float lv[8]; unpack8(loc[k], lv); const float dk = __expf(dec[k]);
#pragma unroll
                for (int e = 0; e < 8; ++e) state[e] = state[e] * dk + lv[e]; }
        }
    }
}

__device__ void scan_out_item(const Params& p, int l, int item, unsigned char* smem) {
    const bf16_t* T = (const bf16_t*)(p.ws + WS_T); const bf16_t* XBC = (const bf16_t*)(p.ws + WS_XBC); const bf16_t* ST = (const bf16_t*)(p.ws + WS_ST);
    bf16_t* BR = (bf16_t*)(p.ws + WS_BR); float* SSQ = (float*)(p.ws + WS_SSQ);
    const int tid = tid_(), wid = __builtin_amdgcn_readfirstlane(tid >> 6), lane = tid & 63, li = lane & 15, quad = lane >> 4;
    const int ph = item & 1, kind = (item >> 1) & 3, bc = item >> 3, b = bc / NCH, cc = bc % NCH, r0 = b * LT + cc * 128, sub = kind & 1; const bool isret = kind < 2;
    constexpr int XS_STR = 528, QK_STR = 272;
    unsigned char* Xs = smem; unsigned char* Qs = smem + 67584; unsigned char* Ks = smem + 102400; float* arrA = (float*)(smem + 137216); float* arrD = (float*)(smem + 145408);
    const int vw = 4 * ph + (wid >> 1), pt0 = 2 * (wid & 1), hsel = 2 * sub + ph;
    __syncthreads();
    for (int q = tid; q < 4096; q += 512) { const int row = q >> 5, c8 = (q & 31) * 8;
        const bf16_t* src = isret ? T + (size_t)(r0 + row) * NTC + C_RV + hsel * 256 + c8 : XBC + (size_t)(r0 + row) * XBCW + hsel * 256 + c8;
        *(bf16x8*)(Xs + row * XS_STR + c8 * 2) = *(const bf16x8*)src; }
    for (int q = tid; q < 2048; q += 512) { const int row = q >> 4, c8 = (q & 15) * 8;
        const bf16_t* sq = isret ? T + (size_t)(r0 + row) * NTC + C_RQ + hsel * 128 + c8 : XBC + (size_t)(r0 + row) * XBCW + 1280 + sub * 128 + c8;
        const bf16_t* sk = isret ? T + (size_t)(r0 + row) * NTC + C_RK + hsel * 128 + c8 : XBC + (size_t)(r0 + row) * XBCW + 1024 + sub * 128 + c8;
        *(bf16x8*)(Qs + row * QK_STR + c8 * 2) = *(const bf16x8*)sq; *(bf16x8*)(Ks + row * QK_STR + c8 * 2) = *(const bf16x8*)sk; }
    float tot0, tot1; scan_prologue(p, l, kind, r0, vw, wid, lane, arrA, arrD, tot0, tot1);
    __syncthreads();
    const int vh = (isret ? 0 : 16) + 8 * sub + vw, vcol = (wid >> 1) * 64 + 16 * pt0;
    const unsigned xsb = (unsigned)(uintptr_t)Xs;
    const int trq = li >> 2, trp = li & 3;
    f32x4 y[8][2];
#pragma unroll
    for (int a = 0; a < 8; ++a) { y[a][0] = (f32x4){0.f, 0.f, 0.f, 0.f}; y[a][1] = (f32x4){0.f, 0.f, 0.f, 0.f}; }
#pragma unroll
    for (int it = 0; it < 8; ++it) {
        const int i0 = 16 * it, ig = i0 + li;
        bf16x8 qf[4];
#pragma unroll
        for (int ks = 0; ks < 4; ++ks) qf[ks] = *(const bf16x8*)(Qs + ig * QK_STR + (32 * ks + 8 * quad) * 2);
        f32x4 st[8];
#pragma unroll
        for (int jt = 0; jt < 8; ++jt) { st[jt] = (f32x4){0.f, 0.f, 0.f, 0.f};
#pragma unroll
            for (int ks = 0; ks < 4; ++ks) { const bf16x8 kf = *(const bf16x8*)(Ks + (16 * jt + li) * QK_STR + (32 * ks + 8 * quad) * 2); st[jt] = MFMA16(kf, qf[ks], st[jt]); } }
#pragma unroll 1
        for (int d = 0; d < 2; ++d) {
            const float* aa = arrA + (d * 8 + wid) * 128; const float* dd = arrD + (d * 8 + wid) * 128;
            const float ai = aa[ig];
            bf16x8 pf[4];
#pragma unroll
            for (int m = 0; m < 4; ++m) { float pv[8];
#pragma unroll
                for (int hf = 0; hf < 2; ++hf) { const int jt = 2 * m + hf, jb = 16 * jt + 4 * quad; const f32x4 aj = *(const f32x4*)(aa + jb), dj = *(const f32x4*)(dd + jb);
#pragma unroll
                    for (int r = 0; r < 4; ++r) { const int j = jb + r; const bool valid = d ? (j >= ig) : (j <= ig); const float e = valid ? __expf(ai - aj[r]) : 0.f; pv[hf * 4 + r] = st[jt][r] * e * dj[r]; } }
                pf[m] = pack8(pv); }
#pragma unroll
            for (int m = 0; m < 4; ++m) { s16x4 vl[2], vhh[2];
#pragma unroll
                for (int pt = 0; pt < 2; ++pt) { const unsigned ad = xsb + (32 * m + 4 * quad + trq) * XS_STR + (vcol + 16 * pt + 4 * trp) * 2; vl[pt] = tr_rd(ad); vhh[pt] = tr_rd(ad + 16 * XS_STR); }
                LGKM0();
#pragma unroll
                for (int pt = 0; pt < 2; ++pt) y[it][pt] = MFMA16(pf[m], MK8(vl[pt], vhh[pt]), y[it][pt]); }
        }
        __builtin_amdgcn_sched_barrier(0);
    }
#pragma unroll 1
    for (int d = 0; d < 2; ++d) {
        const bf16_t* sd = ST + (((size_t)(b * NCH + cc) * 32 + vh) * 2 + d) * 8192;
        f32x4 yi[8][2];
#pragma unroll
        for (int a = 0; a < 8; ++a) { yi[a][0] = (f32x4){0.f, 0.f, 0.f, 0.f}; yi[a][1] = (f32x4){0.f, 0.f, 0.f, 0.f}; }
#pragma unroll 1
        for (int ks = 0; ks < 4; ++ks) {
            const bf16x8 sf0 = *(const bf16x8*)(sd + (16 * pt0 + li) * 128 + 32 * ks + 8 * quad), sf1 = *(const bf16x8*)(sd + (16 * pt0 + 16 + li) * 128 + 32 * ks + 8 * quad);
#pragma unroll
            for (int it = 0; it < 8; ++it) { const bf16x8 qf = *(const bf16x8*)(Qs + (16 * it + li) * QK_STR + (32 * ks + 8 * quad) * 2);
                yi[it][0] = MFMA16(qf, sf0, yi[it][0]); yi[it][1] = MFMA16(qf, sf1, yi[it][1]); } }
        const float* aa = arrA + (d * 8 + wid) * 128;
#pragma unroll
        for (int it = 0; it < 8; ++it) { const f32x4 av = *(const f32x4*)(aa + 16 * it + 4 * quad);
#pragma unroll
            for (int r = 0; r < 4; ++r) { const float e = __expf(av[r]); y[it][0][r] += e * yi[it][0][r]; y[it][1][r] += e * yi[it][1][r]; } }
    }
    const float dsk = isret ? 0.f : p.dsk[l * 16 + sub * 8 + vw];
    __syncthreads();
    float* part = arrA; float* tot = arrD;
#pragma unroll
    for (int it = 0; it < 8; ++it) {
#pragma unroll
        for (int r = 0; r < 4; ++r) { const int il = 16 * it + 4 * quad + r; float a1 = 0.f, a2 = 0.f;
#pragma unroll
            for (int pt = 0; pt < 2; ++pt) { const int cl = vcol + 16 * pt + li; float yv = y[it][pt][r];
                if (!isret) { const float xv = bf2f(*(const bf16_t*)(Xs + il * XS_STR + cl * 2)); yv += dsk * xv;
                    const float z = bf2f(T[(size_t)(r0 + il) * NTC + C_SZ + hsel * 256 + cl]); yv *= silu_f(z); y[it][pt][r] = yv; }
                a1 += yv; a2 += yv * yv; }
#pragma unroll
            for (int o = 1; o < 16; o <<= 1) { a1 += __shfl_xor(a1, o); a2 += __shfl_xor(a2, o); }
            if (li == 0) { part[(wid * 128 + il) * 2] = a1; part[(wid * 128 + il) * 2 + 1] = a2; } }
        __builtin_amdgcn_sched_barrier(0);
    }
    __syncthreads();
    if (tid < 128) { float t1 = 0.f, t2 = 0.f;
#pragma unroll
        for (int w = 0; w < 8; ++w) { t1 += part[(w * 128 + tid) * 2]; t2 += part[(w * 128 + tid) * 2 + 1]; }
        tot[tid * 2] = t1; tot[tid * 2 + 1] = t2;
        if (!isret) SSQ[(size_t)(r0 + tid) * 4 + sub * 2 + ph] = t2; }
    __syncthreads();
    bf16_t* outp = BR + (size_t)(isret ? 1 : 2) * MROWS * 1024 + hsel * 256;
#pragma unroll
    for (int it = 0; it < 8; ++it)
#pragma unroll
        for (int r = 0; r < 4; ++r) { const int il = 16 * it + 4 * quad + r;
            float mu = 0.f, rstd = 1.f;
            if (isret) { const float t1 = tot[il * 2], t2 = tot[il * 2 + 1]; mu = t1 * (1.f / 256.f); const float var = t2 * (1.f / 256.f) - mu * mu; rstd = rsqrtf(fmaxf(var, 0.f) + NEPS); }
#pragma unroll
            for (int pt = 0; pt < 2; ++pt) { const int cl = vcol + 16 * pt + li; float o = (y[it][pt][r] - mu) * rstd;
                if (isret) { const float gz = bf2f(T[(size_t)(r0 + il) * NTC + C_RG + hsel * 256 + cl]); o *= silu_f(gz); }
                outp[(size_t)(r0 + il) * 1024 + cl] = f2bf(o); } }
}

__device__ void phase_attn_local(const Params& p, int l, unsigned char* smem) {
    const int G = gridDim.x;
    const bf16_t* T = (const bf16_t*)(p.ws + WS_T); const bf16_t* KC = (const bf16_t*)(p.ws + WS_KC); const bf16_t* VC = (const bf16_t*)(p.ws + WS_VC); bf16_t* BR = (bf16_t*)(p.ws + WS_BR);
    const int natt = 512 + (l < DEPTH - 1 ? 16 : 0);
    for (int a = blockIdx.x; a < natt; a += G) {
        int b, h, rowq, koff, seq;
        if (a < 512) { const int c = a & 255, i = a >> 8, x = c & 7, j = c >> 3, s = i * 8 + x, combo = s >> 2, subh = s & 3; b = combo >> 1; h = (combo & 1) * 4 + subh; rowq = b * LT + j * 256; koff = 0; seq = LT; }
        else { const int a2 = a - 512; b = a2 >> 3; h = a2 & 7; rowq = b * LT + LSEQ; koff = LSEQ; seq = CTXL; }
        const int kvh = h >> 2;
        const size_t kb = ((size_t)(b * 2 + kvh) * LT + koff) * 128;
        att::attn_dense_body<att::bf16>((const att::bf16*)(T + (size_t)rowq * NTC + C_AQ + h * 128), (const att::bf16*)(KC + kb), (const att::bf16*)(VC + kb),
                                        BR + (size_t)rowq * 1024 + h * 128, T + (size_t)rowq * NTC + C_AG + h * 128, seq, (char*)smem);
        __syncthreads();
    }
    for (int it = blockIdx.x; it < NBATCH * NCH * 8; it += G) scan_local_item(p, l, it, smem);
}

__device__ void phase_scan_out(const Params& p, int l, unsigned char* smem) {
    const bool last = (l == DEPTH - 1);
    for (int it = blockIdx.x; it < NBATCH * NCH * 8; it += gridDim.x) { if (last && ((it >> 3) % NCH) >= 64) continue; scan_out_item(p, l, it, smem); }
}

__global__ void __launch_bounds__(512) mega_fwd(Params p0) {
    extern __shared__ __attribute__((aligned(16))) unsigned char smem[];
    cg::grid_group grid = cg::this_grid();
    const int G = gridDim.x, c = blockIdx.x;
    volatile XLAS unsigned* xst = (volatile XLAS unsigned*)(smem + LDS_BYTES - 16);
    if (threadIdx.x == 0) { xst[0] = 0u; xst[1] = 0u; xst[2] = 0u; xst[3] = 0u; }
    __syncthreads();
    const XcdBarrier xb = xcd_barrier_post((unsigned*)(p0.ws + WS_BAR), xst);
#define GSYNC() xcd_barrier(xb)
    phase0(p0, smem); grid.sync();
    phase0b(p0); GSYNC();
    phase0c(p0); GSYNC();
#pragma unroll 1
    for (int l = 0; l < DEPTH; ++l) {
        const bool last = (l == DEPTH - 1);
        Params p = p0; { unsigned char* w_ = p0.ws; asm volatile("" : "+s"(w_)); p.ws = w_; }
        const bf16_t* U = (const bf16_t*)(p.ws + WS_U); bf16_t* T = (bf16_t*)(p.ws + WS_T); bf16_t* BR = (bf16_t*)(p.ws + WS_BR); bf16_t* MG = (bf16_t*)(p.ws + WS_MG);
#pragma unroll 1
        for (int rep = 0; rep < REP_INPROJ; ++rep) {
        { pg8::Gemm g{U, (const bf16_t*)(p.ws + WS_WIN + (size_t)l * SZ_WIN), DM, DM, 0, 0, 0}; pg8::StaticOrder S; S.init(MROWS / 256, NTC / 256, G, c); pg8::EpiT E{T};
          pg8::gemm_phase<pg8::EpiT, pg8::StaticOrder>((PG8_LAS unsigned char*)smem, g, S, E); }
        GSYNC(); }
        phase_prep(p, l); GSYNC();
#pragma unroll 1
        for (int rep = 0; rep < REP_ATTN; ++rep) { phase_attn_local(p, l, smem); GSYNC(); }
        phase_scan(p); GSYNC();
#pragma unroll 1
        for (int rep = 0; rep < REP_SOUT; ++rep) { phase_scan_out(p, l, smem); GSYNC(); }
        { pg8::Gemm g{BR, (const bf16_t*)(p.ws + WS_WBR + (size_t)l * SZ_WBR), 512, 1024, (size_t)MROWS * 1024 * 2, (size_t)DM * 1024 * 2, 1024}; pg8::TileSegOrder S; S.init(last ? 64 : 66, 6, G, c, last ? 1 : 0);
          pg8::EpiGate E{T, MG, (const float*)(p.ws + WS_SSQ)};
          for (int rep = 0; rep < REP_G23; ++rep) { pg8::gemm_phase<pg8::EpiGate, pg8::TileSegOrder>((PG8_LAS unsigned char*)smem, g, S, E); GSYNC(); } }
        { pg8::Gemm g{MG, (const bf16_t*)(p.ws + WS_WOUT + (size_t)l * SZ_WOUT), DM, DM, 0, 0, 0}; pg8::TileSegOrder S; S.init(last ? 64 : 66, 1, G, c, last ? 1 : 0);
          pg8::EpiOut E{(const float*)(p.ws + WS_XR), (const float*)(p.ws + WS_MOD) + (size_t)l * 3 * 6144 + 4096, (float*)(p.ws + WS_T)};
          for (int rep = 0; rep < REP_G23; ++rep) { pg8::gemm_phase<pg8::EpiOut, pg8::TileSegOrder>((PG8_LAS unsigned char*)smem, g, S, E); GSYNC(); } }
        for (int rep = 0; rep < REP_SYNC; ++rep) GSYNC();
        for (int rep = 1; rep < REP_LN; ++rep) { phase_ln(p, l); GSYNC(); }
        phase_ln(p, l);
        if (!last) GSYNC();
    }
}

extern "C" void kernel_launch(void* const* d_in, const int* in_sizes, int n_in, void* d_out, int out_size, void* d_ws, size_t ws_size, hipStream_t stream) {
    static int grid = 0;
    if (grid == 0) {
        if (n_in != 21 || ws_size < WS_END) { fprintf(stderr, "kernel_launch: need 21 inputs and %zu bytes of workspace (got %d, %zu)\n", (size_t)WS_END, n_in, ws_size); grid = -1; return; }
        int dev = 0, cus = 0, per_cu = 0;
        hipGetDevice(&dev); hipDeviceGetAttribute(&cus, hipDeviceAttributeMultiprocessorCount, dev);
        if (hipFuncSetAttribute((const void*)mega_fwd, hipFuncAttributeMaxDynamicSharedMemorySize, LDS_BYTES) != hipSuccess) { fprintf(stderr, "kernel_launch: hipFuncSetAttribute failed\n"); grid = -1; return; }
        if (hipOccupancyMaxActiveBlocksPerMultiprocessor(&per_cu, (const void*)mega_fwd, 512, LDS_BYTES) != hipSuccess || per_cu < 1) { fprintf(stderr, "kernel_launch: occupancy query failed (%d)\n", per_cu); (void)hipGetLastError(); per_cu = 1; }
        grid = cus * per_cu;
    }
    if (grid < 0) return;
    Params p{};
    const float** pp = (const float**)&p;
    for (int i = 0; i < 21; ++i) pp[i] = (const float*)d_in[i];
    p.out = (float*)d_out; p.ws = (unsigned char*)d_ws;
    void* args[] = {&p};
    if (hipMemsetAsync((unsigned char*)d_ws + WS_BAR, 0, XCD_BAR_WORDS * 4, stream) != hipSuccess) { fprintf(stderr, "kernel_launch: hipMemsetAsync failed\n"); return; }
    hipError_t e = hipLaunchCooperativeKernel((const void*)mega_fwd, dim3(grid), dim3(512), args, LDS_BYTES, stream);
    if (e != hipSuccess) fprintf(stderr, "kernel_launch: cooperative launch failed: %s (grid %d)\n", hipGetErrorString(e), grid);
}
```

Measured before the change: 12.57 ms.

## Precompute sigmoid gates in GEMM epilogue, restructure scan output and weight transpose

The in-projection epilogue now applies the sigmoid to the merge-gate columns once, so the gate epilogue only multiplies by reciprocals, and divisions are swapped for hardware reciprocal intrinsics. The tile ordering for 256-workgroup grids is remapped for XCD locality. The scan output kernel is templated on retention versus SSD, gives each wave half the rows and all four column tiles, and factorises the retention decay exponent into per-row and per-column terms. The weight transpose uses larger tiles with software-prefetched loads, and the barrier struct is rebuilt per sync to reduce register pressure. The factorised decay exponent and the approximate reciprocal may change numerics slightly.

New measurement: 11.67 ms. 7.2% less time.

```diff
diff --git a/kernel.hip b/kernel.hip
--- a/kernel.hip
+++ b/kernel.hip
@@ -25,6 +25,9 @@
 #endif
 #ifndef REP_SOUT
 #define REP_SOUT 1
+#endif
+#ifndef REP_AONLY
+#define REP_AONLY 1
 #endif
 #ifndef REP_G23
 #define REP_G23 1
@@ -70,7 +73,8 @@
 __device__ __forceinline__ float bfhi(unsigned w) { return __uint_as_float(w & 0xffff0000u); }
 __device__ __forceinline__ unsigned cvt_pk(float lo, float hi) { unsigned r; asm volatile("v_cvt_pk_bf16_f32 %0, %1, %2" : "=v"(r) : "v"(lo), "v"(hi)); return r; }
 __device__ __forceinline__ bf16_t f2bf(float f) { return (bf16_t)(cvt_pk(f, 0.f) & 0xffffu); }
-__device__ __forceinline__ float silu_f(float x) { return x / (1.f + __expf(-x)); }
+__device__ __forceinline__ float rcp_f(float x) { return __builtin_amdgcn_rcpf(x); }
+__device__ __forceinline__ float silu_f(float x) { return x * rcp_f(1.f + __expf(-x)); }
 __device__ __forceinline__ bf16x8 pack8(const float* v) { u32x4 w = {cvt_pk(v[0], v[1]), cvt_pk(v[2], v[3]), cvt_pk(v[4], v[5]), cvt_pk(v[6], v[7])}; return *reinterpret_cast<bf16x8*>(&w); }
 __device__ __forceinline__ void unpack8(bf16x8 x, float* v) { u32x4 w = *reinterpret_cast<u32x4*>(&x);
     v[0] = bflo(w.x); v[1] = bfhi(w.x); v[2] = bflo(w.y); v[3] = bfhi(w.y); v[4] = bflo(w.z); v[5] = bfhi(w.z); v[6] = bflo(w.w); v[7] = bfhi(w.w); }
@@ -103,9 +107,11 @@
     int ntiles, nseg, G, c, skipctx;
     __device__ void init(int nMt, int nseg_, int G_, int c_, int skipctx_) { ntiles = nMt * 8; nseg = nseg_; G = G_; c = c_; skipctx = skipctx_; }
     __device__ bool next(int i, Unit& u) const {
-        const int ir = i / nseg; const long t = (long)ir * G + c; if (t >= ntiles) return false;
-        int pm = (int)t / 8; if (skipctx && pm >= 32) pm += 1;
-        u.pm = pm; u.pn = (int)t % 8; u.seg = i % nseg; return true;
+        const int ir = i / nseg; int pm, pn;
+        if (G == 256) { const int x = c & 7, j = c >> 3; pm = ir * 32 + x * 4 + (j >> 3); pn = j & 7; if (pm * 8 >= ntiles) return false; }
+        else { const long t = (long)ir * G + c; if (t >= ntiles) return false; pm = (int)t / 8; pn = (int)t % 8; }
+        if (skipctx && pm >= 32) pm += 1;
+        u.pm = pm; u.pn = pn; u.seg = i % nseg; return true;
     }
 };
 
@@ -114,12 +120,16 @@
     bf16_t* O;
     __device__ __forceinline__ bool operator()(f32x4 (&acc)[2][2][4][2], const Unit& u, int wr, int wc, int fr, int fq) const {
         const int row0 = u.pm * BM + wr * 64 + fr, col0 = u.pn * BM + wc * 32 + 8 * fq;
+        const bool isgate = (u.pn >= C_MG / 256) && (u.pn < C_DT / 256);
 #pragma unroll
         for (int ai = 0; ai < 2; ++ai)
 #pragma unroll
             for (int m = 0; m < 4; ++m) { bf16_t* rowp = O + (size_t)(row0 + ai * HALF + m * 16) * NTC + col0;
 #pragma unroll
-                for (int bj = 0; bj < 2; ++bj) { const f32x4 v0 = acc[ai][bj][m][0], v1 = acc[ai][bj][m][1];
+                for (int bj = 0; bj < 2; ++bj) { f32x4 v0 = acc[ai][bj][m][0], v1 = acc[ai][bj][m][1];
+                    if (isgate) {
+#pragma unroll
+                        for (int e = 0; e < 4; ++e) { v0[e] = rcp_f(1.f + __expf(-v0[e])); v1[e] = rcp_f(1.f + __expf(-v1[e])); } }
                     u32x4 w; w.x = cvt_pk(v0[0], v0[1]); w.y = cvt_pk(v0[2], v0[3]); w.z = cvt_pk(v1[0], v1[1]); w.w = cvt_pk(v1[2], v1[3]);
                     *(u32x4*)(rowp + bj * HALF) = w; } }
         return true;
@@ -143,17 +153,16 @@
                     float f[8];
                     if (seg == 1) { float x[8], y[8]; unpack8(*(const bf16x8*)(gp + bj * HALF), x); unpack8(*(const bf16x8*)(gp + DM + bj * HALF), y);
 #pragma unroll
-                        for (int e = 0; e < 8; ++e) f[e] = (1.f + __expf(-y[e])) / (1.f + __expf(-x[e]));
+                        for (int e = 0; e < 8; ++e) f[e] = x[e] * rcp_f(y[e]);
                     } else if (seg == 3) { float x[8], y[8]; unpack8(*(const bf16x8*)(gp + DM + bj * HALF), x); unpack8(*(const bf16x8*)(gp + 2 * DM + bj * HALF), y);
-                        const float ir = 1.f / rho0;
-#pragma unroll
-                        for (int e = 0; e < 8; ++e) f[e] = ir * (1.f + __expf(-y[e])) / (1.f + __expf(-x[e]));
-                    } else if (seg == 4) { const float q = rho0 / rho1;
+#pragma unroll
+                        for (int e = 0; e < 8; ++e) f[e] = x[e] * rcp_f(y[e] * rho0);
+                    } else if (seg == 4) { const float q = rho0 * rcp_f(rho1);
 #pragma unroll
                         for (int e = 0; e < 8; ++e) f[e] = q;
                     } else { float x[8]; unpack8(*(const bf16x8*)(gp + 2 * DM + bj * HALF), x);
 #pragma unroll
-                        for (int e = 0; e < 8; ++e) f[e] = rho1 / (1.f + __expf(-x[e]));
+                        for (int e = 0; e < 8; ++e) f[e] = rho1 * x[e];
                     }
                     f32x4 v0 = acc[ai][bj][m][0], v1 = acc[ai][bj][m][1];
 #pragma unroll
@@ -428,7 +437,7 @@
   for (int r = 0; r < 16; ++r) { int orow = crow(r, hi);
 #pragma unroll
     for (int d0 = 0; d0 < 4; ++d0) { const float gx = __uint_as_float(((unsigned)Gw[(long)orow * LDQ + d0 * 32 + r32]) << 16);
-      const float val = o[d0][r] * rli[r] * (gx / (1.f + __expf(-gx)));
+      const float val = o[d0][r] * rli[r] * (gx * __builtin_amdgcn_rcpf(1.f + __expf(-gx)));
       Ow[(long)orow * LDO + d0 * 32 + r32] = (unsigned short)(cvtpk(val, 0.f) & 0xffffu); } }
 #undef SLOAD
 #undef SWRITE
@@ -519,35 +528,51 @@
 
 __device__ __forceinline__ int win_src_col(int n) { return n < 7168 ? n : (n < 14336 ? n + 32 : (n < 14368 ? n - 7168 : -1)); }
 
-__device__ __forceinline__ void tr_tile(const float* __restrict__ W, int ldw, bool isin, bf16_t* __restrict__ WT, int K, int n0, int k0, float* tile, const float* __restrict__ rowscale) {
-    const int tid = tid_();
-    { const int kl = tid >> 3, n8 = (tid & 7) * 8; const int sn = isin ? win_src_col(n0 + n8) : n0 + n8;
-      f32x4 a = {0.f, 0.f, 0.f, 0.f}, b = a;
-      if (sn >= 0) { const float* sp = W + (size_t)(k0 + kl) * ldw + sn; a = *(const f32x4*)sp; b = *(const f32x4*)(sp + 4); }
-      if (rowscale) { const float rs = rowscale[k0 + kl]; a *= rs; b *= rs; }
-      float* tp = tile + kl * 65 + n8;
-      tp[0] = a[0]; tp[1] = a[1]; tp[2] = a[2]; tp[3] = a[3]; tp[4] = b[0]; tp[5] = b[1]; tp[6] = b[2]; tp[7] = b[3]; }
-    __syncthreads();
-    { const int nl = tid >> 3, k8 = (tid & 7) * 8; float v[8];
-#pragma unroll
-      for (int e = 0; e < 8; ++e) v[e] = tile[(k8 + e) * 65 + nl];
-      *(bf16x8*)(WT + (size_t)(n0 + nl) * K + k0 + k8) = pack8(v); }
-    __syncthreads();
+struct TrJob { const float* W; bf16_t* WT; const float* rs; int ldw, K, n0, k0; bool isin; };
+__device__ __forceinline__ void tr_decode(const Params& p, int it, TrJob& j) {
+    constexpr int PER_L = 3648 + 768 + 512;
+    const int l = it / PER_L, r = it % PER_L;
+    bf16_t* WIN = (bf16_t*)(p.ws + WS_WIN); bf16_t* WBR = (bf16_t*)(p.ws + WS_WBR); bf16_t* WOUT = (bf16_t*)(p.ws + WS_WOUT);
+    if (r < 3648) { j.W = p.w_in + (size_t)l * DM * INW; j.ldw = INW; j.isin = true; j.WT = WIN + (size_t)l * NTC * DM; j.K = DM; j.n0 = (r % 114) * 128; j.k0 = (r / 114) * 64; j.rs = nullptr; }
+    else if (r < 3648 + 768) { const int r2 = r - 3648, br = r2 / 256, r3 = r2 % 256; j.W = p.wbr + (size_t)(l * 3 + br) * 1024 * DM; j.ldw = DM; j.isin = false; j.WT = WBR + (size_t)(l * 3 + br) * DM * 1024; j.K = 1024;
+        j.n0 = (r3 % 16) * 128; j.k0 = (r3 / 16) * 64; j.rs = br == 1 ? p.rgn + l * 1024 : br == 2 ? p.snw + l * 1024 : nullptr; }
+    else { const int r2 = r - 4416; j.W = p.wout + (size_t)l * DM * DM; j.ldw = DM; j.isin = false; j.WT = WOUT + (size_t)l * DM * DM; j.K = DM; j.n0 = (r2 % 16) * 128; j.k0 = (r2 / 16) * 64; j.rs = nullptr; }
+}
+__device__ __forceinline__ void tr_load(const TrJob& j, int tid, f32x4 (&v)[4]) {
+    const int kl = tid >> 3, n16 = (tid & 7) * 16;
+#pragma unroll
+    for (int h = 0; h < 2; ++h) { const int n = j.n0 + n16 + 8 * h; const int sn = j.isin ? win_src_col(n) : n;
+        if (sn >= 0) { const float* sp = j.W + (size_t)(j.k0 + kl) * j.ldw + sn; v[2 * h] = *(const f32x4*)sp; v[2 * h + 1] = *(const f32x4*)(sp + 4); }
+        else { v[2 * h] = (f32x4){0.f, 0.f, 0.f, 0.f}; v[2 * h + 1] = (f32x4){0.f, 0.f, 0.f, 0.f}; } }
+    if (j.rs) { const float rs = j.rs[j.k0 + kl];
+#pragma unroll
+        for (int q = 0; q < 4; ++q) v[q] *= rs; }
 }
 
 __device__ void phase0(const Params& p, unsigned char* smem) {
     float* tile = (float*)smem;
     const int G = gridDim.x, tid = tid_();
-    bf16_t* WIN = (bf16_t*)(p.ws + WS_WIN); bf16_t* WBR = (bf16_t*)(p.ws + WS_WBR); bf16_t* WOUT = (bf16_t*)(p.ws + WS_WOUT);
-    constexpr int PER_L = 7296 + 1536 + 1024, NTR = DEPTH * PER_L;
-    for (int it = blockIdx.x; it < NTR; it += G) {
-        const int l = it / PER_L, r = it % PER_L;
-        if (r < 7296) { const int nt = r % 228, kt = r / 228;
-            tr_tile(p.w_in + (size_t)l * DM * INW, INW, true, WIN + (size_t)l * NTC * DM, DM, nt * 64, kt * 64, tile, nullptr);
-        } else if (r < 7296 + 1536) { const int r2 = r - 7296, br = r2 / 512, r3 = r2 % 512, nt = r3 % 32, kt = r3 / 32;
-            tr_tile(p.wbr + (size_t)(l * 3 + br) * 1024 * DM, DM, false, WBR + (size_t)(l * 3 + br) * DM * 1024, 1024, nt * 64, kt * 64, tile, br == 1 ? p.rgn + l * 1024 : br == 2 ? p.snw + l * 1024 : nullptr);
-        } else { const int r2 = r - 8832, nt = r2 % 32, kt = r2 / 32;
-            tr_tile(p.wout + (size_t)l * DM * DM, DM, false, WOUT + (size_t)l * DM * DM, DM, nt * 64, kt * 64, tile, nullptr);
+    constexpr int NTR = DEPTH * (3648 + 768 + 512);
+    {
+        TrJob cur, nxt; f32x4 v[4], vn[4];
+        int it = blockIdx.x;
+        if (it < NTR) { tr_decode(p, it, cur); tr_load(cur, tid, v); }
+        for (; it < NTR; it += G) {
+            const bool hn = it + G < NTR;
+            if (hn) { tr_decode(p, it + G, nxt); tr_load(nxt, tid, vn); }
+            { const int kl = tid >> 3, n16 = (tid & 7) * 16; float* tp = tile + kl * 129 + n16;
+#pragma unroll
+              for (int q = 0; q < 4; ++q) { tp[4 * q] = v[q][0]; tp[4 * q + 1] = v[q][1]; tp[4 * q + 2] = v[q][2]; tp[4 * q + 3] = v[q][3]; } }
+            __syncthreads();
+            { const int nl = tid >> 2, k16 = (tid & 3) * 16; float o[16];
+#pragma unroll
+              for (int e = 0; e < 16; ++e) o[e] = tile[(k16 + e) * 129 + nl];
+              bf16_t* dp = cur.WT + (size_t)(cur.n0 + nl) * cur.K + cur.k0 + k16;
+              *(bf16x8*)dp = pack8(o); *(bf16x8*)(dp + 8) = pack8(o + 8); }
+            __syncthreads();
+            if (hn) { cur = nxt;
+#pragma unroll
+                for (int q = 0; q < 4; ++q) v[q] = vn[q]; }
         }
     }
     float* ADAP = (float*)(p.ws + WS_ADAP);
@@ -797,14 +822,15 @@
     }
 }
 
+template <bool isret>
 __device__ void scan_out_item(const Params& p, int l, int item, unsigned char* smem) {
     const bf16_t* T = (const bf16_t*)(p.ws + WS_T); const bf16_t* XBC = (const bf16_t*)(p.ws + WS_XBC); const bf16_t* ST = (const bf16_t*)(p.ws + WS_ST);
     bf16_t* BR = (bf16_t*)(p.ws + WS_BR); float* SSQ = (float*)(p.ws + WS_SSQ);
     const int tid = tid_(), wid = __builtin_amdgcn_readfirstlane(tid >> 6), lane = tid & 63, li = lane & 15, quad = lane >> 4;
-    const int ph = item & 1, kind = (item >> 1) & 3, bc = item >> 3, b = bc / NCH, cc = bc % NCH, r0 = b * LT + cc * 128, sub = kind & 1; const bool isret = kind < 2;
+    const int ph = item & 1, kind = (item >> 1) & 3, bc = item >> 3, b = bc / NCH, cc = bc % NCH, r0 = b * LT + cc * 128, sub = kind & 1;
     constexpr int XS_STR = 528, QK_STR = 272;
     unsigned char* Xs = smem; unsigned char* Qs = smem + 67584; unsigned char* Ks = smem + 102400; float* arrA = (float*)(smem + 137216); float* arrD = (float*)(smem + 145408);
-    const int vw = 4 * ph + (wid >> 1), pt0 = 2 * (wid & 1), hsel = 2 * sub + ph;
+    const int vw = 4 * ph + (wid >> 1), ih = wid & 1, hsel = 2 * sub + ph;
     __syncthreads();
     for (int q = tid; q < 4096; q += 512) { const int row = q >> 5, c8 = (q & 31) * 8;
         const bf16_t* src = isret ? T + (size_t)(r0 + row) * NTC + C_RV + hsel * 256 + c8 : XBC + (size_t)(r0 + row) * XBCW + hsel * 256 + c8;
@@ -815,96 +841,123 @@
         *(bf16x8*)(Qs + row * QK_STR + c8 * 2) = *(const bf16x8*)sq; *(bf16x8*)(Ks + row * QK_STR + c8 * 2) = *(const bf16x8*)sk; }
     float tot0, tot1; scan_prologue(p, l, kind, r0, vw, wid, lane, arrA, arrD, tot0, tot1);
     __syncthreads();
-    const int vh = (isret ? 0 : 16) + 8 * sub + vw, vcol = (wid >> 1) * 64 + 16 * pt0;
+    const int vh = (isret ? 0 : 16) + 8 * sub + vw, vcol = (wid >> 1) * 64;
     const unsigned xsb = (unsigned)(uintptr_t)Xs;
     const int trq = li >> 2, trp = li & 3;
-    f32x4 y[8][2];
-#pragma unroll
-    for (int a = 0; a < 8; ++a) { y[a][0] = (f32x4){0.f, 0.f, 0.f, 0.f}; y[a][1] = (f32x4){0.f, 0.f, 0.f, 0.f}; }
-#pragma unroll
-    for (int it = 0; it < 8; ++it) {
-        const int i0 = 16 * it, ig = i0 + li;
-        bf16x8 qf[4];
-#pragma unroll
-        for (int ks = 0; ks < 4; ++ks) qf[ks] = *(const bf16x8*)(Qs + ig * QK_STR + (32 * ks + 8 * quad) * 2);
-        f32x4 st[8];
-#pragma unroll
-        for (int jt = 0; jt < 8; ++jt) { st[jt] = (f32x4){0.f, 0.f, 0.f, 0.f};
-#pragma unroll
-            for (int ks = 0; ks < 4; ++ks) { const bf16x8 kf = *(const bf16x8*)(Ks + (16 * jt + li) * QK_STR + (32 * ks + 8 * quad) * 2); st[jt] = MFMA16(kf, qf[ks], st[jt]); } }
+    f32x4 y[4][4];
+#pragma unroll
+    for (int a = 0; a < 4; ++a)
+#pragma unroll
+        for (int n = 0; n < 4; ++n) y[a][n] = (f32x4){0.f, 0.f, 0.f, 0.f};
 #pragma unroll 1
-        for (int d = 0; d < 2; ++d) {
-            const float* aa = arrA + (d * 8 + wid) * 128; const float* dd = arrD + (d * 8 + wid) * 128;
+    for (int d = 0; d < 2; ++d) {
+        const float* aa = arrA + (d * 8 + wid) * 128; const float* dd = arrD + (d * 8 + wid) * 128;
+        const float aref = aa[64];
+        float gj[8][4];
+        if constexpr (isret) {
+#pragma unroll
+            for (int jt = 0; jt < 8; ++jt) { const f32x4 aj = *(const f32x4*)(aa + 16 * jt + 4 * quad);
+#pragma unroll
+                for (int r = 0; r < 4; ++r) gj[jt][r] = __expf(aref - aj[r]); }
+        } else {
+#pragma unroll
+            for (int jt = 0; jt < 8; ++jt)
+#pragma unroll
+                for (int r = 0; r < 4; ++r) gj[jt][r] = 0.f;
+        }
+#pragma unroll
+        for (int itl = 0; itl < 4; ++itl) {
+            const int i0 = 64 * ih + 16 * itl, ig = i0 + li;
+            bf16x8 qf[4];
+#pragma unroll
+            for (int ks = 0; ks < 4; ++ks) qf[ks] = *(const bf16x8*)(Qs + ig * QK_STR + (32 * ks + 8 * quad) * 2);
+            f32x4 st[8];
+#pragma unroll
+            for (int jt = 0; jt < 8; ++jt) { st[jt] = (f32x4){0.f, 0.f, 0.f, 0.f};
+#pragma unroll
+                for (int ks = 0; ks < 4; ++ks) { const bf16x8 kf = *(const bf16x8*)(Ks + (16 * jt + li) * QK_STR + (32 * ks + 8 * quad) * 2); st[jt] = MFMA16(kf, qf[ks], st[jt]); } }
             const float ai = aa[ig];
+            const float gi = __expf(ai - aref);
             bf16x8 pf[4];
 #pragma unroll
             for (int m = 0; m < 4; ++m) { float pv[8];
 #pragma unroll
-                for (int hf = 0; hf < 2; ++hf) { const int jt = 2 * m + hf, jb = 16 * jt + 4 * quad; const f32x4 aj = *(const f32x4*)(aa + jb), dj = *(const f32x4*)(dd + jb);
-#pragma unroll
-                    for (int r = 0; r < 4; ++r) { const int j = jb + r; const bool valid = d ? (j >= ig) : (j <= ig); const float e = valid ? __expf(ai - aj[r]) : 0.f; pv[hf * 4 + r] = st[jt][r] * e * dj[r]; } }
+                for (int hf = 0; hf < 2; ++hf) { const int jt = 2 * m + hf, jb = 16 * jt + 4 * quad;
+                    if constexpr (isret) {
+#pragma unroll
+                        for (int r = 0; r < 4; ++r) { const int j = jb + r; const bool valid = d ? (j >= ig) : (j <= ig); pv[hf * 4 + r] = valid ? st[jt][r] * (gi * gj[jt][r]) : 0.f; }
+                    } else { const f32x4 aj = *(const f32x4*)(aa + jb), dj = *(const f32x4*)(dd + jb);
+#pragma unroll
+                        for (int r = 0; r < 4; ++r) { const int j = jb + r; const bool valid = d ? (j >= ig) : (j <= ig); const float e = valid ? __expf(ai - aj[r]) : 0.f; pv[hf * 4 + r] = st[jt][r] * e * dj[r]; } } }
                 pf[m] = pack8(pv); }
 #pragma unroll
-            for (int m = 0; m < 4; ++m) { s16x4 vl[2], vhh[2];
-#pragma unroll
-                for (int pt = 0; pt < 2; ++pt) { const unsigned ad = xsb + (32 * m + 4 * quad + trq) * XS_STR + (vcol + 16 * pt + 4 * trp) * 2; vl[pt] = tr_rd(ad); vhh[pt] = tr_rd(ad + 16 * XS_STR); }
+            for (int m = 0; m < 4; ++m) { s16x4 vl[4], vhh[4];
+#pragma unroll
+                for (int pt = 0; pt < 4; ++pt) { const unsigned ad = xsb + (32 * m + 4 * quad + trq) * XS_STR + (vcol + 16 * pt + 4 * trp) * 2; vl[pt] = tr_rd(ad); vhh[pt] = tr_rd(ad + 16 * XS_STR); }
                 LGKM0();
 #pragma unroll
-                for (int pt = 0; pt < 2; ++pt) y[it][pt] = MFMA16(pf[m], MK8(vl[pt], vhh[pt]), y[it][pt]); }
+                for (int pt = 0; pt < 4; ++pt) y[itl][pt] = MFMA16(pf[m], MK8(vl[pt], vhh[pt]), y[itl][pt]); }
+            __builtin_amdgcn_sched_barrier(0);
         }
-        __builtin_amdgcn_sched_barrier(0);
     }
 #pragma unroll 1
     for (int d = 0; d < 2; ++d) {
         const bf16_t* sd = ST + (((size_t)(b * NCH + cc) * 32 + vh) * 2 + d) * 8192;
-        f32x4 yi[8][2];
-#pragma unroll
-        for (int a = 0; a < 8; ++a) { yi[a][0] = (f32x4){0.f, 0.f, 0.f, 0.f}; yi[a][1] = (f32x4){0.f, 0.f, 0.f, 0.f}; }
+        f32x4 yi[4][4];
+#pragma unroll
+        for (int a = 0; a < 4; ++a)
+#pragma unroll
+            for (int n = 0; n < 4; ++n) yi[a][n] = (f32x4){0.f, 0.f, 0.f, 0.f};
 #pragma unroll 1
         for (int ks = 0; ks < 4; ++ks) {
-            const bf16x8 sf0 = *(const bf16x8*)(sd + (16 * pt0 + li) * 128 + 32 * ks + 8 * quad), sf1 = *(const bf16x8*)(sd + (16 * pt0 + 16 + li) * 128 + 32 * ks + 8 * quad);
-#pragma unroll
-            for (int it = 0; it < 8; ++it) { const bf16x8 qf = *(const bf16x8*)(Qs + (16 * it + li) * QK_STR + (32 * ks + 8 * quad) * 2);
-                yi[it][0] = MFMA16(qf, sf0, yi[it][0]); yi[it][1] = MFMA16(qf, sf1, yi[it][1]); } }
+            bf16x8 sf[4];
+#pragma unroll
+            for (int pt = 0; pt < 4; ++pt) sf[pt] = *(const bf16x8*)(sd + (16 * pt + li) * 128 + 32 * ks + 8 * quad);
+#pragma unroll
+            for (int itl = 0; itl < 4; ++itl) { const bf16x8 qf = *(const bf16x8*)(Qs + (64 * ih + 16 * itl + li) * QK_STR + (32 * ks + 8 * quad) * 2);
+#pragma unroll
+                for (int pt = 0; pt < 4; ++pt) yi[itl][pt] = MFMA16(qf, sf[pt], yi[itl][pt]); } }
         const float* aa = arrA + (d * 8 + wid) * 128;
 #pragma unroll
-        for (int it = 0; it < 8; ++it) { const f32x4 av = *(const f32x4*)(aa + 16 * it + 4 * quad);
-#pragma unroll
-            for (int r = 0; r < 4; ++r) { const float e = __expf(av[r]); y[it][0][r] += e * yi[it][0][r]; y[it][1][r] += e * yi[it][1][r]; } }
+        for (int itl = 0; itl < 4; ++itl) { const f32x4 av = *(const f32x4*)(aa + 64 * ih + 16 * itl + 4 * quad);
+#pragma unroll
+            for (int r = 0; r < 4; ++r) { const float e = __expf(av[r]);
+#pragma unroll
+                for (int pt = 0; pt < 4; ++pt) y[itl][pt][r] += e * yi[itl][pt][r]; } }
     }
     const float dsk = isret ? 0.f : p.dsk[l * 16 + sub * 8 + vw];
     __syncthreads();
     float* part = arrA; float* tot = arrD;
 #pragma unroll
-    for (int it = 0; it < 8; ++it) {
-#pragma unroll
-        for (int r = 0; r < 4; ++r) { const int il = 16 * it + 4 * quad + r; float a1 = 0.f, a2 = 0.f;
-#pragma unroll
-            for (int pt = 0; pt < 2; ++pt) { const int cl = vcol + 16 * pt + li; float yv = y[it][pt][r];
+    for (int itl = 0; itl < 4; ++itl) {
+#pragma unroll
+        for (int r = 0; r < 4; ++r) { const int il = 64 * ih + 16 * itl + 4 * quad + r; float a1 = 0.f, a2 = 0.f;
+#pragma unroll
+            for (int pt = 0; pt < 4; ++pt) { const int cl = vcol + 16 * pt + li; float yv = y[itl][pt][r];
                 if (!isret) { const float xv = bf2f(*(const bf16_t*)(Xs + il * XS_STR + cl * 2)); yv += dsk * xv;
-                    const float z = bf2f(T[(size_t)(r0 + il) * NTC + C_SZ + hsel * 256 + cl]); yv *= silu_f(z); y[it][pt][r] = yv; }
+                    const float z = bf2f(T[(size_t)(r0 + il) * NTC + C_SZ + hsel * 256 + cl]); yv *= silu_f(z); y[itl][pt][r] = yv; }
                 a1 += yv; a2 += yv * yv; }
 #pragma unroll
             for (int o = 1; o < 16; o <<= 1) { a1 += __shfl_xor(a1, o); a2 += __shfl_xor(a2, o); }
-            if (li == 0) { part[(wid * 128 + il) * 2] = a1; part[(wid * 128 + il) * 2 + 1] = a2; } }
+            if (li == 0) { part[((wid >> 1) * 128 + il) * 2] = a1; part[((wid >> 1) * 128 + il) * 2 + 1] = a2; } }
         __builtin_amdgcn_sched_barrier(0);
     }
     __syncthreads();
     if (tid < 128) { float t1 = 0.f, t2 = 0.f;
 #pragma unroll
-        for (int w = 0; w < 8; ++w) { t1 += part[(w * 128 + tid) * 2]; t2 += part[(w * 128 + tid) * 2 + 1]; }
+        for (int w = 0; w < 4; ++w) { t1 += part[(w * 128 + tid) * 2]; t2 += part[(w * 128 + tid) * 2 + 1]; }
         tot[tid * 2] = t1; tot[tid * 2 + 1] = t2;
         if (!isret) SSQ[(size_t)(r0 + tid) * 4 + sub * 2 + ph] = t2; }
     __syncthreads();
     bf16_t* outp = BR + (size_t)(isret ? 1 : 2) * MROWS * 1024 + hsel * 256;
 #pragma unroll
-    for (int it = 0; it < 8; ++it)
-#pragma unroll
-        for (int r = 0; r < 4; ++r) { const int il = 16 * it + 4 * quad + r;
+    for (int itl = 0; itl < 4; ++itl)
+#pragma unroll
+        for (int r = 0; r < 4; ++r) { const int il = 64 * ih + 16 * itl + 4 * quad + r;
             float mu = 0.f, rstd = 1.f;
             if (isret) { const float t1 = tot[il * 2], t2 = tot[il * 2 + 1]; mu = t1 * (1.f / 256.f); const float var = t2 * (1.f / 256.f) - mu * mu; rstd = rsqrtf(fmaxf(var, 0.f) + NEPS); }
 #pragma unroll
-            for (int pt = 0; pt < 2; ++pt) { const int cl = vcol + 16 * pt + li; float o = (y[it][pt][r] - mu) * rstd;
+            for (int pt = 0; pt < 4; ++pt) { const int cl = vcol + 16 * pt + li; float o = (y[itl][pt][r] - mu) * rstd;
                 if (isret) { const float gz = bf2f(T[(size_t)(r0 + il) * NTC + C_RG + hsel * 256 + cl]); o *= silu_f(gz); }
                 outp[(size_t)(r0 + il) * 1024 + cl] = f2bf(o); } }
 }
@@ -913,6 +966,8 @@
     const int G = gridDim.x;
     const bf16_t* T = (const bf16_t*)(p.ws + WS_T); const bf16_t* KC = (const bf16_t*)(p.ws + WS_KC); const bf16_t* VC = (const bf16_t*)(p.ws + WS_VC); bf16_t* BR = (bf16_t*)(p.ws + WS_BR);
     const int natt = 512 + (l < DEPTH - 1 ? 16 : 0);
+#pragma unroll 1
+    for (int rep = 0; rep < REP_AONLY; ++rep)
     for (int a = blockIdx.x; a < natt; a += G) {
         int b, h, rowq, koff, seq;
         if (a < 512) { const int c = a & 255, i = a >> 8, x = c & 7, j = c >> 3, s = i * 8 + x, combo = s >> 2, subh = s & 3; b = combo >> 1; h = (combo & 1) * 4 + subh; rowq = b * LT + j * 256; koff = 0; seq = LT; }
@@ -928,7 +983,7 @@
 
 __device__ void phase_scan_out(const Params& p, int l, unsigned char* smem) {
     const bool last = (l == DEPTH - 1);
-    for (int it = blockIdx.x; it < NBATCH * NCH * 8; it += gridDim.x) { if (last && ((it >> 3) % NCH) >= 64) continue; scan_out_item(p, l, it, smem); }
+    for (int it = blockIdx.x; it < NBATCH * NCH * 8; it += gridDim.x) { if (last && ((it >> 3) % NCH) >= 64) continue; if (((it >> 1) & 3) < 2) scan_out_item<true>(p, l, it, smem); else scan_out_item<false>(p, l, it, smem); }
 }
 
 __global__ void __launch_bounds__(512) mega_fwd(Params p0) {
@@ -938,8 +993,8 @@
     volatile XLAS unsigned* xst = (volatile XLAS unsigned*)(smem + LDS_BYTES - 16);
     if (threadIdx.x == 0) { xst[0] = 0u; xst[1] = 0u; xst[2] = 0u; xst[3] = 0u; }
     __syncthreads();
-    const XcdBarrier xb = xcd_barrier_post((unsigned*)(p0.ws + WS_BAR), xst);
-#define GSYNC() xcd_barrier(xb)
+    (void)xcd_barrier_post((unsigned*)(p0.ws + WS_BAR), xst);
+#define GSYNC() do { XcdBarrier b_; { unsigned char* w_ = p0.ws; asm volatile("" : "+s"(w_)); b_.bar = (unsigned*)(w_ + WS_BAR); } b_.x = xb_xcc_id(); b_.st = (volatile XLAS unsigned*)(smem + LDS_BYTES - 16); xcd_barrier(b_); } while (0)
     phase0(p0, smem); grid.sync();
     phase0b(p0); GSYNC();
     phase0c(p0); GSYNC();
```
